# Kernel tuning notes

Measured on AMD Instinct MI355X. Metric: run time of the kernel, lower is better.

## Reference

```python
"""Hybrid conditioned decoder trunk: 4 layers.
Even layers: stick-breaking attention heads + forgetting-attention (FoX) heads as parallel head groups
(one combined input projection, concatenated heads, one output projection).
Odd layers: multi-scale causal pooling mixer (PoolFormer style, 4 channel groups with windows 2/4/8/16).
Every layer: causal depthwise-conv gated MLP channel mixer. Pre-RMSNorm with adaLN shift/scale/gate from c.
Inputs: x (BATCH, SEQ, D_MODEL), c (BATCH, D_MODEL), plus parameters. Output: (BATCH, SEQ, D_MODEL).
"""
import jax, jax.numpy as jnp
from jax import lax

D_MODEL = 2048
BATCH = 4
SEQ = 2048
DEPTH = 4

HEAD_DIM = 128
N_HEADS = D_MODEL // HEAD_DIM
N_SB_HEADS = N_HEADS // 2
N_FOX_HEADS = N_HEADS - N_SB_HEADS
Q_BLOCK = 128
POOL_WINDOWS = (2, 4, 8, 16)
N_POOL_GROUPS = len(POOL_WINDOWS)
POOL_GROUP = D_MODEL // N_POOL_GROUPS
D_FF = ((int(8 * D_MODEL / 3) + 255) // 256) * 256
CONV_WIDTH = 3
N_MOD = 6
EPS = 1e-6
N_ATTN_LAYERS = (DEPTH + 1) // 2
N_POOL_LAYERS = DEPTH // 2


def rms_norm(x, gain):
    xf = x.astype(jnp.float32)
    y = xf * lax.rsqrt(jnp.mean(xf * xf, axis=-1, keepdims=True) + EPS)
    return (y * gain.astype(jnp.float32)).astype(x.dtype)


def modulate(h, shift, scale):
    return h * (1.0 + scale[:, None, :]) + shift[:, None, :]


def attention_mixer(h, w_in, b_forget, w_out):
    """Heads [0, N_SB_HEADS): stick-breaking; heads [N_SB_HEADS, N_HEADS): forgetting attention."""
    B, S, D = h.shape
    proj = h @ w_in
    qkv = proj[..., :3 * D].reshape(B, S, 3, N_HEADS, HEAD_DIM)
    q = qkv[:, :, 0].transpose(0, 2, 1, 3)
    k = qkv[:, :, 1].transpose(0, 2, 1, 3)
    v = qkv[:, :, 2].transpose(0, 2, 1, 3)
    f_logit = proj[..., 3 * D:].astype(jnp.float32) + b_forget.astype(jnp.float32)
    F = jnp.cumsum(jax.nn.log_sigmoid(f_logit), axis=1).transpose(0, 2, 1)
    nb = S // Q_BLOCK
    q_blocks = q.reshape(B, N_HEADS, nb, Q_BLOCK, HEAD_DIM).transpose(2, 0, 1, 3, 4)
    F_blocks = F.reshape(B, N_FOX_HEADS, nb, Q_BLOCK).transpose(2, 0, 1, 3)
    starts = jnp.arange(nb, dtype=jnp.int32) * Q_BLOCK
    s_idx = jnp.arange(S)
    v_sb, v_fx = v[:, :N_SB_HEADS], v[:, N_SB_HEADS:]
    scale = HEAD_DIM ** -0.5

    def block(args):
        qb, Fq, start = args
        t_idx = start + jnp.arange(Q_BLOCK)
        z = jnp.einsum('bhqd,bhkd->bhqk', qb, k).astype(jnp.float32) * scale
        z_sb, z_fx = z[:, :N_SB_HEADS], z[:, N_SB_HEADS:]
        strict = s_idx[None, :] < t_idx[:, None]
        log_rest = jnp.where(strict, jax.nn.log_sigmoid(-z_sb), 0.0)
        log_after = lax.cumsum(log_rest, axis=3, reverse=True) - log_rest
        w_sb = jnp.where(strict, jnp.exp(jax.nn.log_sigmoid(z_sb) + log_after), 0.0)
        o_sb = jnp.einsum('bhqk,bhkd->bhqd', w_sb.astype(v.dtype), v_sb)
        causal = s_idx[None, :] <= t_idx[:, None]
        logits = z_fx + Fq[..., :, None] - F[:, :, None, :]
        p = jax.nn.softmax(jnp.where(causal, logits, -jnp.inf), axis=-1)
        o_fx = jnp.einsum('bhqk,bhkd->bhqd', p.astype(v.dtype), v_fx)
        return jnp.concatenate([o_sb, o_fx], axis=1)

    out = lax.map(block, (q_blocks, F_blocks, starts))
    out = out.transpose(1, 0, 3, 2, 4).reshape(B, S, D)
    return out @ w_out


def pool_mixer(h, w_pool, pool_scale):
    """Per channel group g: trailing mean over POOL_WINDOWS[g] positions minus token, group linear map, channel scale."""
    B, S, D = h.shape
    hf = h.astype(jnp.float32).reshape(B, S, N_POOL_GROUPS, POOL_GROUP)
    cs = jnp.cumsum(hf, axis=1)
    pos = jnp.arange(S)
    diffs = []
    for g, w in enumerate(POOL_WINDOWS):
        c_g = cs[:, :, g]
        lagged = jnp.pad(c_g, ((0, 0), (w, 0), (0, 0)))[:, :S]
        count = jnp.minimum(pos + 1, w).astype(jnp.float32)[None, :, None]
        diffs.append((c_g - lagged) / count - hf[:, :, g])
    d = jnp.stack(diffs, axis=2).astype(h.dtype)
    y = jnp.einsum('bsgc,gce->bsge', d, w_pool).reshape(B, S, D)
    return y * pool_scale


def conv_ffn(h, w_up, conv_w, conv_b, w_down):
    S = h.shape[1]
    u = h @ w_up
    up = jnp.pad(u, ((0, 0), (CONV_WIDTH - 1, 0), (0, 0)))
    y = conv_b
    for i in range(CONV_WIDTH):
        y = y + up[:, i:i + S] * conv_w[i]
    a, g = jnp.split(y, 2, axis=-1)
    return (jax.nn.silu(g) * a) @ w_down


def setup_inputs(seed: int = 0) -> dict:
    key = jax.random.key(seed)
    ks = jax.random.split(key, 16)
    n = jax.random.normal
    D, F2 = D_MODEL, 2 * D_FF
    return {
        "x": n(ks[0], (BATCH, SEQ, D), jnp.float32),
        "c": n(ks[1], (BATCH, D), jnp.float32),
        "w_mod": n(ks[2], (DEPTH, D, N_MOD * D), jnp.float32) * (0.5 * D ** -0.5),
        "b_mod": n(ks[3], (DEPTH, N_MOD * D), jnp.float32) * 0.02,
        "norm_gain": 1.0 + 0.1 * n(ks[4], (DEPTH, 2, D), jnp.float32),
        "w_attn_in": n(ks[5], (N_ATTN_LAYERS, D, 3 * D + N_FOX_HEADS), jnp.float32) * D ** -0.5,
        "b_forget": jax.random.uniform(ks[6], (N_ATTN_LAYERS, N_FOX_HEADS), jnp.float32, 1.0, 4.0),
        "w_attn_out": n(ks[7], (N_ATTN_LAYERS, D, D), jnp.float32) * D ** -0.5,
        "w_pool": n(ks[8], (N_POOL_LAYERS, N_POOL_GROUPS, POOL_GROUP, POOL_GROUP), jnp.float32) * POOL_GROUP ** -0.5,
        "pool_scale": 1.0 + 0.1 * n(ks[9], (N_POOL_LAYERS, D), jnp.float32),
        "w_up": n(ks[10], (DEPTH, D, F2), jnp.float32) * D ** -0.5,
        "conv_w": n(ks[11], (DEPTH, CONV_WIDTH, F2), jnp.float32) * CONV_WIDTH ** -0.5,
        "conv_b": n(ks[12], (DEPTH, F2), jnp.float32) * 0.02,
        "w_down": n(ks[13], (DEPTH, D_FF, D), jnp.float32) * D_FF ** -0.5,
        "final_gain": 1.0 + 0.1 * n(ks[14], (D,), jnp.float32),
    }


def reference(x, c, w_mod, b_mod, norm_gain, w_attn_in, b_forget, w_attn_out, w_pool, pool_scale,
              w_up, conv_w, conv_b, w_down, final_gain):
    cond = jax.nn.silu(c)
    for l in range(DEPTH):
        mod = cond @ w_mod[l] + b_mod[l]
        sh1, sc1, g1, sh2, sc2, g2 = jnp.split(mod, N_MOD, axis=-1)
        h = modulate(rms_norm(x, norm_gain[l, 0]), sh1, sc1)
        i = l // 2
        if l % 2 == 0:
            y = attention_mixer(h, w_attn_in[i], b_forget[i], w_attn_out[i])
        else:
            y = pool_mixer(h, w_pool[i], pool_scale[i])
        x = x + g1[:, None, :] * y
        h = modulate(rms_norm(x, norm_gain[l, 1]), sh2, sc2)
        x = x + g2[:, None, :] * conv_ffn(h, w_up[l], conv_w[l], conv_b[l], w_down[l])
    return rms_norm(x, final_gain)
```

## Files before the change

kernel.hip:

```cpp
#include <hip/hip_runtime.h>
#include <cstdio>
#include <cstdint>

#ifndef MK_N_LAUNCHES
#define MK_N_LAUNCHES 1
#endif

constexpr int BATCH = 4, SEQ = 2048, DM = 2048, DEPTH = 4, NH = 16, HD = 128, NSB = 8, NFX = 8;
constexpr int M = BATCH * SEQ;
constexpr int DFF = 5632, F2 = 2 * DFF;
constexpr int NQKV = 3 * DM;
constexpr int NIN = NQKV + NFX;
constexpr int NMOD = 6 * DM;
constexpr float EPS = 1e-6f;
constexpr float LOG2E = 1.4426950408889634f;
constexpr float ATT_SCALE = 0.08838834764831845f;
constexpr float SB_EXIT = 1e-24f;

namespace pg8 {
#define PG8_LAS __attribute__((address_space(3)))
typedef unsigned short bf16_t;
typedef short bf16x8 __attribute__((ext_vector_type(8)));
typedef float f32x4 __attribute__((ext_vector_type(4)));
typedef unsigned u32x4 __attribute__((ext_vector_type(4)));
constexpr int BM = 256, BK = 64, HALF = 128, HTB = HALF * BK * 2, STAGE_BYTES = 8 * HTB, NXCD = 8, WGM = 8;

__host__ __device__ __forceinline__ int lds_byte(int r, int c) { const int st = (r >> 4) * 2 + (c >> 5), rr = r & 15, cc = c & 31, ob = rr * 64 + cc * 2; return st * 1024 + (ob ^ (((ob >> 9) & 1) << 5)); }
__host__ __device__ __forceinline__ void stage_rc(int b, int& R, int& C) { const int st = b / 1024, sb = b % 1024, swz = sb ^ (((sb >> 9) & 1) << 5); R = (st >> 1) * 16 + swz / 64; C = (st & 1) * 32 + (swz % 64) / 2; }
__host__ __device__ __forceinline__ int perm32(int rho) { const int n = rho >> 4, i = rho & 15; return 8 * (i >> 2) + 4 * n + (i & 3); }

struct Unit { int pm, pn; };
struct Gemm { const bf16_t* A; const bf16_t* Bt; int M, N, K, lda, grouped; };

struct StaticOrder {
    int nM, nN, nwg, G, c;
    __host__ __device__ void init(int M_, int N_, int G_, int c_) { nM = M_ / BM; nN = N_ / BM; nwg = nM * nN; G = G_; c = c_; }
    __host__ __device__ bool next(int i, Unit& u) const {
        const long L = (long)i * G + c; if (L >= nwg) return false;
        int wgid = (int)L; { const int q = nwg / NXCD, r = nwg % NXCD, xcd = wgid % NXCD, off = wgid / NXCD; wgid = (xcd < r ? xcd * (q + 1) : r * (q + 1) + (xcd - r) * q) + off; }
        const int nig = WGM * nN, gid = wgid / nig, fm = gid * WGM, gsz = (nM - fm) < WGM ? (nM - fm) : WGM;
        u.pm = fm + ((wgid % nig) % gsz); u.pn = (wgid % nig) / gsz; return true;
    }
    __device__ __forceinline__ void a_ready(const Unit&) const {}
    __device__ __forceinline__ void done(const Unit&) const {}
};

__device__ __forceinline__ unsigned cvt_pk_bf16(float lo, float hi) { unsigned r; asm volatile("v_cvt_pk_bf16_f32 %0, %1, %2" : "=v"(r) : "v"(lo), "v"(hi)); return r; }

struct EpiBf16 {
    static constexpr bool PERM = true, AFTER_DRAIN = false;
    bf16_t* O; int ldc; int split_cols; size_t split_stride;
    __device__ __forceinline__ void operator()(const f32x4 (&acc)[2][2][4][2], const Unit& u, int wr, int wc, int fr, int fq) const {
        const int row0 = u.pm * BM + wr * 64 + fr; int colt = u.pn * BM; bf16_t* base = O;
        if (split_cols) { const int t = colt / split_cols; base += (size_t)t * split_stride; colt -= t * split_cols; }
        const int col0 = colt + wc * 32 + 8 * fq;
#pragma unroll
        for (int ai = 0; ai < 2; ++ai)
#pragma unroll
            for (int m = 0; m < 4; ++m) { bf16_t* rowp = base + (size_t)(row0 + ai * HALF + m * 16) * ldc + col0;
#pragma unroll
                for (int bj = 0; bj < 2; ++bj) { const f32x4 v0 = acc[ai][bj][m][0], v1 = acc[ai][bj][m][1];
                    u32x4 w; w.x = cvt_pk_bf16(v0[0], v0[1]); w.y = cvt_pk_bf16(v0[2], v0[3]); w.z = cvt_pk_bf16(v1[0], v1[1]); w.w = cvt_pk_bf16(v1[2], v1[3]);
                    *(u32x4*)(rowp + bj * HALF) = w; } }
    }
};
struct EpiResid {
    static constexpr bool PERM = false, AFTER_DRAIN = false;
    const float* xin; float* xout; const float* gate; const float* pscale;
    __device__ __forceinline__ void operator()(const f32x4 (&acc)[2][2][4][2], const Unit& u, int wr, int wc, int fr, int fq) const {
        const int row0 = u.pm * BM + wr * 64 + fr, col0 = u.pn * BM + wc * 32 + 4 * fq; const int b = u.pm >> 3;
        f32x4 gv[2][2];
#pragma unroll
        for (int bj = 0; bj < 2; ++bj)
#pragma unroll
            for (int n = 0; n < 2; ++n) { gv[bj][n] = *(const f32x4*)(gate + (size_t)b * NMOD + col0 + bj * HALF + n * 16);
                if (pscale) gv[bj][n] = gv[bj][n] * *(const f32x4*)(pscale + col0 + bj * HALF + n * 16); }
#pragma unroll
        for (int ai = 0; ai < 2; ++ai)
#pragma unroll
            for (int m = 0; m < 4; ++m) { const size_t off = (size_t)(row0 + ai * HALF + m * 16) * DM + col0;
#pragma unroll
                for (int bj = 0; bj < 2; ++bj)
#pragma unroll
                    for (int n = 0; n < 2; ++n) { const f32x4 xv = *(const f32x4*)(xin + off + bj * HALF + n * 16);
                        *(f32x4*)(xout + off + bj * HALF + n * 16) = xv + gv[bj][n] * acc[ai][bj][m][n]; }
                asm volatile("" ::: "memory"); }
    }
};

template <class Epi, class Sched, bool ALIGN_EPI = false, bool SP2 = false>
__device__ __forceinline__ void gemm_phase(PG8_LAS unsigned char* lds, const Gemm g, const Sched& S, const Epi& E, const int tid) {
    const int wid = __builtin_amdgcn_readfirstlane(tid >> 6), lane = tid & 63, wr = wid >> 2, wc = wid & 3, fr = lane & 15, fq = lane >> 4;
    const int K = g.K, nt = K / BK, lda = g.lda;
    unsigned voffA[2], voffB[2];
#pragma unroll
    for (int i = 0; i < 2; ++i) { int R, C; stage_rc(tid * 16 + i * 8192, R, C); const int Rb = Epi::PERM ? ((R & ~31) + perm32(R & 31)) : R;
        voffA[i] = (unsigned)(R * lda + C) * 2u; voffB[i] = (unsigned)(Rb * K + C) * 2u; }
    const size_t kstep = (size_t)(BK * 2);
    const size_t hstepA = (size_t)HALF * lda * 2, hstepB = (size_t)HALF * K * 2;
    const size_t tstepA = 2 * hstepA, tstepB = 2 * hstepB;
    const unsigned ldsw = (unsigned)wid * 1024u;
    const int aoff = lds_byte(wr * 64 + fr, fq * 8), boff = lds_byte(wc * 32 + fr, fq * 8);
#define PG8_UA(u) ((const char*)g.A + (size_t)(u).pm * tstepA + (g.grouped ? (size_t)((u).pn >> 1) * (size_t)K * 2 : (size_t)0))
#define PG8_UB(u) ((const char*)g.Bt + (size_t)(u).pn * tstepB)
#define PG8_SA(b, h) (((b) * 2 + (h)) * HTB)
#define PG8_SB(b, h) ((4 + (b) * 2 + (h)) * HTB)
#define PG8_STAGE(bufoff, gbase, voff) do { _Pragma("unroll") for (int _i = 0; _i < 2; ++_i) \
        __builtin_amdgcn_global_load_lds((const unsigned*)((const char*)(gbase) + (voff)[_i]), (PG8_LAS unsigned*)(lds + (bufoff) + ldsw + _i * 8192), 16, 0, 0); } while (0)
#define PG8_LDA(dst, b, h) do { _Pragma("unroll") for (int m = 0; m < 4; ++m) _Pragma("unroll") for (int k = 0; k < 2; ++k) dst[m][k] = *(const PG8_LAS bf16x8*)(lds + PG8_SA(b, h) + aoff + m * 2048 + k * 1024); } while (0)
#define PG8_LDB(dst, b, h) do { _Pragma("unroll") for (int n = 0; n < 2; ++n) _Pragma("unroll") for (int k = 0; k < 2; ++k) dst[n][k] = *(const PG8_LAS bf16x8*)(lds + PG8_SB(b, h) + boff + n * 2048 + k * 1024); } while (0)
#define PG8_MMA(ai, bj, At, Bt) do { __builtin_amdgcn_s_setprio(1); _Pragma("unroll") for (int m = 0; m < 4; ++m) _Pragma("unroll") for (int n = 0; n < 2; ++n) _Pragma("unroll") for (int k = 0; k < 2; ++k) \
        acc[ai][bj][m][n] = __builtin_amdgcn_mfma_f32_16x16x32_bf16(Bt[n][k], At[m][k], acc[ai][bj][m][n], 0, 0, 0); __builtin_amdgcn_s_setprio(0); } while (0)
#define PG8_WAIT_V(n) asm volatile("s_waitcnt vmcnt(" #n ")" ::: "memory")
#define PG8_WAIT_L(n) asm volatile("s_waitcnt lgkmcnt(" #n ")" ::: "memory")
#define PG8_BAR __builtin_amdgcn_s_barrier()
#define PG8_SCHED __builtin_amdgcn_sched_barrier(0)
    Unit cur, nxt; int ui = 0;
    if (!S.next(0, cur)) return;
    f32x4 acc[2][2][4][2];
#pragma unroll
    for (int a = 0; a < 2; ++a)
#pragma unroll
        for (int b = 0; b < 2; ++b)
#pragma unroll
            for (int m = 0; m < 4; ++m)
#pragma unroll
                for (int n = 0; n < 2; ++n) acc[a][b][m][n] = (f32x4){0.f, 0.f, 0.f, 0.f};
    bf16x8 At[4][2], B0[2][2], B1[2][2];
    const char* cA = PG8_UA(cur); const char* cB = PG8_UB(cur);
    S.a_ready(cur);
    if constexpr (SP2) {
        PG8_STAGE(PG8_SB(0, 0), cB, voffB); PG8_STAGE(PG8_SB(0, 1), cB + hstepB, voffB); PG8_STAGE(PG8_SA(0, 0), cA, voffA); PG8_STAGE(PG8_SA(0, 1), cA + hstepA, voffA);
        if (wr == 1) PG8_BAR;
        PG8_WAIT_V(2); PG8_BAR;
        PG8_STAGE(PG8_SB(1, 0), cB + kstep, voffB); PG8_STAGE(PG8_SA(1, 0), cA + kstep, voffA); PG8_STAGE(PG8_SB(1, 1), cB + hstepB + kstep, voffB);
        PG8_WAIT_V(6); PG8_BAR;
    } else {
        PG8_STAGE(PG8_SB(0, 0), cB, voffB); PG8_STAGE(PG8_SA(0, 0), cA, voffA); PG8_STAGE(PG8_SB(0, 1), cB + hstepB, voffB); PG8_STAGE(PG8_SA(0, 1), cA + hstepA, voffA);
        if (wr == 1) PG8_BAR;
        PG8_WAIT_V(4); PG8_BAR;
        PG8_STAGE(PG8_SB(1, 0), cB + kstep, voffB); PG8_STAGE(PG8_SA(1, 0), cA + kstep, voffA); PG8_STAGE(PG8_SB(1, 1), cB + hstepB + kstep, voffB);
        PG8_WAIT_V(6); PG8_BAR;
    }
    for (;;) {
        const bool has_next = S.next(ui + 1, nxt);
        const char* nA = has_next ? PG8_UA(nxt) : cA; const char* nB = has_next ? PG8_UB(nxt) : cB;
        for (int t = 0; t < nt; t += 2) {
            const bool last = (t == nt - 2);
            const char* a1 = cA + (size_t)(t + 1) * kstep;
            const char* a2 = last ? nA : cA + (size_t)(t + 2) * kstep; const char* b2 = last ? nB : cB + (size_t)(t + 2) * kstep;
            const char* a3 = a2 + kstep; const char* b3 = b2 + kstep;
            if (last && has_next) S.a_ready(nxt);
            if constexpr (SP2) {
            PG8_LDB(B0, 0, 0); PG8_LDB(B1, 0, 1); PG8_SCHED; PG8_LDA(At, 0, 0); PG8_STAGE(PG8_SA(1, 1), a1 + hstepA, voffA);
            PG8_WAIT_V(8); PG8_WAIT_L(0); PG8_BAR; PG8_MMA(0, 0, At, B0); PG8_MMA(0, 1, At, B1); PG8_BAR; PG8_SCHED;
            PG8_LDA(At, 0, 1); PG8_STAGE(PG8_SB(0, 0), b2, voffB); PG8_STAGE(PG8_SB(0, 1), b2 + hstepB, voffB); PG8_STAGE(PG8_SA(0, 0), a2, voffA);
            PG8_WAIT_V(8); PG8_WAIT_L(0); PG8_BAR; PG8_MMA(1, 0, At, B0); PG8_MMA(1, 1, At, B1); PG8_BAR; PG8_SCHED;
            PG8_LDB(B0, 1, 0); PG8_LDB(B1, 1, 1); PG8_SCHED; PG8_LDA(At, 1, 0); PG8_STAGE(PG8_SA(0, 1), a2 + hstepA, voffA);
            PG8_WAIT_V(8); PG8_WAIT_L(0); PG8_BAR; PG8_MMA(0, 0, At, B0); PG8_MMA(0, 1, At, B1); PG8_BAR; PG8_SCHED;
            PG8_LDA(At, 1, 1); PG8_STAGE(PG8_SB(1, 0), b3, voffB); PG8_STAGE(PG8_SB(1, 1), b3 + hstepB, voffB); PG8_STAGE(PG8_SA(1, 0), a3, voffA);
            PG8_WAIT_V(8); PG8_WAIT_L(0); PG8_BAR; PG8_MMA(1, 0, At, B0); PG8_MMA(1, 1, At, B1); PG8_BAR; PG8_SCHED;
            } else {
            PG8_LDB(B0, 0, 0); PG8_SCHED; PG8_LDA(At, 0, 0); PG8_STAGE(PG8_SA(1, 1), a1 + hstepA, voffA);
            PG8_WAIT_L(8); PG8_BAR; PG8_WAIT_L(0); PG8_MMA(0, 0, At, B0); PG8_BAR; PG8_SCHED;
            PG8_LDB(B1, 0, 1); PG8_STAGE(PG8_SB(0, 0), b2, voffB);
            PG8_BAR; PG8_WAIT_L(0); PG8_MMA(0, 1, At, B1); PG8_BAR;
            PG8_LDA(At, 0, 1); PG8_STAGE(PG8_SA(0, 0), a2, voffA);
            PG8_BAR; PG8_WAIT_L(0); PG8_MMA(1, 0, At, B0); PG8_BAR; PG8_SCHED;
            PG8_STAGE(PG8_SB(0, 1), b2 + hstepB, voffB);
            PG8_WAIT_V(6); PG8_BAR; PG8_MMA(1, 1, At, B1); PG8_BAR;
            PG8_LDB(B0, 1, 0); PG8_SCHED; PG8_LDA(At, 1, 0); PG8_STAGE(PG8_SA(0, 1), a2 + hstepA, voffA);
            PG8_WAIT_L(8); PG8_BAR; PG8_WAIT_L(0); PG8_MMA(0, 0, At, B0); PG8_BAR; PG8_SCHED;
            PG8_LDB(B1, 1, 1); PG8_STAGE(PG8_SB(1, 0), b3, voffB);
            PG8_BAR; PG8_WAIT_L(0); PG8_MMA(0, 1, At, B1); PG8_BAR;
            PG8_LDA(At, 1, 1); PG8_STAGE(PG8_SA(1, 0), a3, voffA);
            PG8_BAR; PG8_WAIT_L(0); PG8_MMA(1, 0, At, B0); PG8_BAR; PG8_SCHED;
            PG8_STAGE(PG8_SB(1, 1), b3 + hstepB, voffB);
            PG8_WAIT_V(6); PG8_BAR; PG8_MMA(1, 1, At, B1); PG8_BAR;
            }
        }
        if constexpr (ALIGN_EPI) { if (wr == 0) PG8_BAR; }
        if constexpr (!Epi::AFTER_DRAIN) { E(acc, cur, wr, wc, fr, fq); S.done(cur); }
        if (!has_next) break;
#pragma unroll
        for (int a = 0; a < 2; ++a)
#pragma unroll
            for (int b = 0; b < 2; ++b)
#pragma unroll
                for (int m = 0; m < 4; ++m)
#pragma unroll
                    for (int n = 0; n < 2; ++n) acc[a][b][m][n] = (f32x4){0.f, 0.f, 0.f, 0.f};
        cur = nxt; cA = nA; cB = nB; ++ui;
        if constexpr (ALIGN_EPI) { if (wr == 1) PG8_BAR; }
    }
    PG8_WAIT_V(0);
    if constexpr (!ALIGN_EPI) { if (wr == 0) PG8_BAR; }
    PG8_BAR;
#undef PG8_UA
#undef PG8_UB
#undef PG8_SA
#undef PG8_SB
#undef PG8_STAGE
#undef PG8_LDA
#undef PG8_LDB
#undef PG8_MMA
#undef PG8_WAIT_V
#undef PG8_WAIT_L
#undef PG8_BAR
#undef PG8_SCHED
}
}

#define GAS __attribute__((address_space(1)))
#define LAS __attribute__((address_space(3)))
typedef unsigned short bf16;
typedef unsigned v4u __attribute__((ext_vector_type(4)));
typedef unsigned v2u __attribute__((ext_vector_type(2)));
typedef float f32x4 __attribute__((ext_vector_type(4)));
typedef float f32x16 __attribute__((ext_vector_type(16)));
typedef short bf16x8 __attribute__((ext_vector_type(8)));
typedef short s16x4 __attribute__((ext_vector_type(4)));
typedef GAS unsigned gu32;
#define RLX_AGENT __ATOMIC_RELAXED, __HIP_MEMORY_SCOPE_AGENT
#define LDS_WAIT() asm volatile("s_waitcnt lgkmcnt(0)" ::: "memory")
#define VM_WAIT() asm volatile("s_waitcnt vmcnt(0)" ::: "memory")
__device__ __forceinline__ unsigned pk2(float lo, float hi) { unsigned r; asm volatile("v_cvt_pk_bf16_f32 %0, %1, %2" : "=v"(r) : "v"(lo), "v"(hi)); return r; }
__device__ __forceinline__ float bflo(unsigned w) { return __uint_as_float(w << 16); }
__device__ __forceinline__ float bfhi(unsigned w) { return __uint_as_float(w & 0xffff0000u); }

#define XB_TMO      128
#define XB_XCNT(j)  (256  + 64 * (j))
#define XB_XSUB(j)  (1280 + 64 * (j))
#define XB_XGEN(j)  (2304 + 64 * (j))
#define XB_TOP      3328
#define XB_TOPGEN   3392
#define XCD_BAR_WORDS 3456
#define XB_SPIN_CAP (1u << 18)
__device__ __forceinline__ unsigned xb_ld(unsigned* p)              { return __hip_atomic_load(p, __ATOMIC_RELAXED, __HIP_MEMORY_SCOPE_AGENT); }
__device__ __forceinline__ unsigned xb_add(unsigned* p, unsigned v) { return __hip_atomic_fetch_add(p, v, __ATOMIC_RELAXED, __HIP_MEMORY_SCOPE_AGENT); }
__device__ __forceinline__ unsigned xb_xcc_id() { return (unsigned)__builtin_amdgcn_s_getreg((3 << 11) | 20) & 0xFu; }
#define XB_SPIN(cond, bar) do { unsigned _sp = 0; while (cond) { __builtin_amdgcn_s_sleep(1); \
    if ((++_sp & 255u) == 0u) { if (xb_ld(&(bar)[XB_TMO])) break; if (_sp > XB_SPIN_CAP) { atomicAdd(&(bar)[XB_TMO], 1u); break; } } } } while (0)
struct XcdBarrier { unsigned* bar; unsigned x; volatile LAS unsigned* st; };
__device__ __forceinline__ XcdBarrier xcd_barrier_post(unsigned* bar, volatile LAS unsigned* st) {
    XcdBarrier b; b.bar = bar; b.x = xb_xcc_id(); b.st = st;
    if (threadIdx.x == 0) (void)xb_add(&bar[XB_XCNT(b.x)], 1u);
    return b;
}
__device__ __forceinline__ void xcd_barrier_complete(unsigned* bar, unsigned x, unsigned& nloc, unsigned& nx) {
    const unsigned G = gridDim.x * gridDim.y * gridDim.z;
    unsigned sum, cnt, mine, sp = 0u;
    for (;;) {
        sum = 0u; cnt = 0u; mine = 0u;
#pragma unroll
        for (unsigned j = 0; j < 16; ++j) { const unsigned c = xb_ld(&bar[XB_XCNT(j)]); sum += c; cnt += (c > 0u) ? 1u : 0u; mine = (j == x) ? c : mine; }
        if (sum == G) break;
        __builtin_amdgcn_s_sleep(1);
        if ((++sp & 255u) == 0u) { if (xb_ld(&bar[XB_TMO])) break; if (sp > XB_SPIN_CAP) { atomicAdd(&bar[XB_TMO], 1u); break; } }
    }
    nloc = mine > 0u ? mine : 1u; nx = cnt > 0u ? cnt : 1u;
}
__device__ __forceinline__ void xcd_barrier(const XcdBarrier& b) {
    asm volatile("s_waitcnt vmcnt(0)" ::: "memory");
    __syncthreads();
    if (threadIdx.x == 0) {
        unsigned* bar = b.bar;
        __builtin_amdgcn_s_waitcnt(0);
        unsigned nloc = b.st[0], nx = b.st[1];
        if (nloc == 0u) { xcd_barrier_complete(bar, b.x, nloc, nx); b.st[0] = nloc; b.st[1] = nx; }
        const unsigned old = xb_add(&bar[XB_XSUB(b.x)], 1u);
        const unsigned gen = old / nloc;
        if (old + 1u == (gen + 1u) * nloc) {
            __builtin_amdgcn_fence(__ATOMIC_RELEASE, "agent");
            asm volatile("s_waitcnt vmcnt(0)" ::: "memory");
            const unsigned og = xb_add(&bar[XB_TOP], 1u);
            const unsigned tg = og / nx;
            if (og + 1u == (tg + 1u) * nx) xb_add(&bar[XB_TOPGEN], 1u);
            else XB_SPIN(xb_ld(&bar[XB_TOPGEN]) == tg, bar);
            __builtin_amdgcn_fence(__ATOMIC_ACQUIRE, "agent");
            xb_add(&bar[XB_XGEN(b.x)], 1u);
            asm volatile("s_waitcnt vmcnt(0)" ::: "memory");
        } else {
            XB_SPIN(xb_ld(&bar[XB_XGEN(b.x)]) == gen, bar);
            __builtin_amdgcn_fence(__ATOMIC_ACQUIRE, "agent");
            asm volatile("s_waitcnt vmcnt(0)" ::: "memory");
        }
    }
    __syncthreads();
}

constexpr size_t MiB = 1u << 20;
constexpr size_t WS_CTL = 0, CTL_ZERO_BYTES = 1 * MiB;
constexpr size_t WS_MOD = 1 * MiB;
constexpr size_t WS_RSTD = 2 * MiB;
constexpr size_t WS_FLOG = 3 * MiB;
constexpr size_t WS_MODP = 4 * MiB;
constexpr size_t WS_WIN = 32 * MiB;
constexpr size_t WS_WOUT = 80 * MiB;
constexpr size_t WS_WPOOL = 96 * MiB;
constexpr size_t WS_WUP = 100 * MiB;
constexpr size_t WS_WDOWN = 276 * MiB;
constexpr size_t WS_H = 364 * MiB;
constexpr size_t WS_Q = 396 * MiB, WS_K = 428 * MiB, WS_V = 460 * MiB;
constexpr size_t WS_AO = 492 * MiB;
constexpr size_t WS_U = 524 * MiB;
constexpr size_t WS_ACT = 700 * MiB;
constexpr size_t WS_END = 788 * MiB;
constexpr int CW_BAR = 4096;
constexpr int CW_QUEUE = 16384;

constexpr int SCR_BYTES = 133120;
constexpr int MISC_OFF = SCR_BYTES;
constexpr int LDS_BYTES = 147456;
constexpr int NWAVES = 8;


struct Args { const float* in[15]; float* out; unsigned char* ws; int ph_lo, ph_hi; };
enum { I_X = 0, I_C, I_WMOD, I_BMOD, I_GAIN, I_WIN, I_BF, I_WOUT, I_WPOOL, I_PSCALE, I_WUP, I_CONVW, I_CONVB, I_WDOWN, I_FGAIN };
__device__ __forceinline__ int opaque_zero() { int z = 0; asm volatile("" : "+s"(z)); return z; }
__device__ __forceinline__ int opaque_v(int v) { asm volatile("" : "+v"(v)); return v; }
__device__ __forceinline__ int opaque_s(int v) { asm volatile("" : "+s"(v)); return v; }
#define ARG_IN(k) (args.in[(k) + zz])
#define ARG_OUT() ((&args.out)[zz])
#define ARG_WS() ((&args.ws)[zz])
#define PHASE_LOCALS const int zz = opaque_zero(); const int tid = opaque_v((int)threadIdx.x), bid = opaque_s((int)blockIdx.x), lane = tid & 63, wave = __builtin_amdgcn_readfirstlane(tid >> 6), G = gridDim.x; unsigned char* const ws = ARG_WS(); (void)lane; (void)wave; (void)G; (void)ws; (void)bid

__device__ __forceinline__ float wave_sum(float v) {
#pragma unroll
    for (int o = 1; o < 64; o <<= 1) v += __shfl_xor(v, o);
    return v;
}
__device__ __forceinline__ float silu_f(float v) { return v / (1.f + __expf(-v)); }

__device__ __forceinline__ void transpose_tile(const float* W, int ldw, int K, bf16* WT, int k0, int n0, LAS float* scr, int lane) {
    const int kq = lane >> 4, nc = (lane & 15) * 4;
    f32x4 v[16];
#pragma unroll
    for (int i = 0; i < 16; ++i) v[i] = *(const GAS f32x4*)(W + (size_t)(k0 + 4 * i + kq) * ldw + n0 + nc);
#pragma unroll
    for (int i = 0; i < 16; ++i) { LAS float* s = scr + (4 * i + kq) * 65 + nc; s[0] = v[i].x; s[1] = v[i].y; s[2] = v[i].z; s[3] = v[i].w; }
    LDS_WAIT(); asm volatile("" ::: "memory");
    const int c = lane & 7, nr = lane >> 3;
#pragma unroll
    for (int j = 0; j < 8; ++j) { const int n = nr + 8 * j; const LAS float* s = scr + (8 * c) * 65 + n;
        v4u o; o.x = pk2(s[0 * 65], s[1 * 65]); o.y = pk2(s[2 * 65], s[3 * 65]); o.z = pk2(s[4 * 65], s[5 * 65]); o.w = pk2(s[6 * 65], s[7 * 65]);
        *(GAS v4u*)(WT + (size_t)(n0 + n) * K + k0 + 8 * c) = o; }
    LDS_WAIT(); asm volatile("" ::: "memory");
}
__device__ __forceinline__ void p0_prologue(const Args& args, LAS unsigned char* lds) {
    PHASE_LOCALS;
    LAS float* scr = (LAS float*)(lds + wave * 16640);
    const int gw = bid * NWAVES + wave, NGW = G * NWAVES;
    constexpr int MOD_ITEMS = DEPTH * 32 * (NMOD / 256);
    float* modp = (float*)(ws + WS_MODP);
    { const float* c_in = ARG_IN(I_C); const float* w_mod = ARG_IN(I_WMOD);
    for (int it = gw; it < MOD_ITEMS; it += NGW) {
        const int l = it / (32 * 48), rem = it % (32 * 48), kc = rem / 48, nb = rem % 48;
        const int k0 = kc * 64, n = nb * 256 + lane * 4;
        { f32x4 cb;
          cb.x = silu_f(c_in[0 * DM + k0 + lane]); cb.y = silu_f(c_in[1 * DM + k0 + lane]); cb.z = silu_f(c_in[2 * DM + k0 + lane]); cb.w = silu_f(c_in[3 * DM + k0 + lane]);
          *(LAS f32x4*)(scr + 4 * lane) = cb; }
        LDS_WAIT(); asm volatile("" ::: "memory");
        f32x4 acc[4] = {};
        const float* wp = w_mod + ((size_t)l * DM + k0) * NMOD + n;
#pragma unroll 16
        for (int kk = 0; kk < 64; ++kk) {
            const f32x4 w = *(const GAS f32x4*)(wp + (size_t)kk * NMOD);
            const f32x4 s = *(const LAS f32x4*)(scr + 4 * kk);
            acc[0] = acc[0] + w * s.x; acc[1] = acc[1] + w * s.y; acc[2] = acc[2] + w * s.z; acc[3] = acc[3] + w * s.w;
        }
        LDS_WAIT(); asm volatile("" ::: "memory");
#pragma unroll
        for (int b = 0; b < 4; ++b) *(GAS f32x4*)(modp + (((size_t)kc * DEPTH + l) * BATCH + b) * NMOD + n) = acc[b];
    } }
    constexpr int T_IN = (DM / 64) * (NQKV / 64), T_OUT = (DM / 64) * (DM / 64), T_POOL = 8 * 8, T_UP = (DM / 64) * (F2 / 64), T_DOWN = (DFF / 64) * (DM / 64);
    constexpr int E0 = 2 * T_IN, E1 = E0 + 2 * T_OUT, E2 = E1 + 8 * T_POOL, E3 = E2 + 4 * T_UP, T_ALL = E3 + 4 * T_DOWN;
    for (int it = gw; it < T_ALL; it += NGW) {
        const float* W; bf16* WT; int ldw, K, N, r;
        if (it < E0)      { const int i = it / T_IN;  r = it % T_IN;  W = ARG_IN(I_WIN) + (size_t)i * DM * NIN;  ldw = NIN; K = DM;  N = NQKV; WT = (bf16*)(ws + WS_WIN) + (size_t)i * NQKV * DM; }
        else if (it < E1) { const int q = it - E0, i = q / T_OUT;  r = q % T_OUT;  W = ARG_IN(I_WOUT) + (size_t)i * DM * DM;  ldw = DM;  K = DM;  N = DM;   WT = (bf16*)(ws + WS_WOUT) + (size_t)i * DM * DM; }
        else if (it < E2) { const int q = it - E1, i = q / T_POOL; r = q % T_POOL; W = ARG_IN(I_WPOOL) + (size_t)i * 512 * 512; ldw = 512; K = 512; N = 512;  WT = (bf16*)(ws + WS_WPOOL) + (size_t)i * 512 * 512; }
        else if (it < E3) { const int q = it - E2, i = q / T_UP;   r = q % T_UP;   W = ARG_IN(I_WUP) + (size_t)i * DM * F2;    ldw = F2;  K = DM;  N = F2;   WT = (bf16*)(ws + WS_WUP) + (size_t)i * F2 * DM; }
        else              { const int q = it - E3, i = q / T_DOWN; r = q % T_DOWN; W = ARG_IN(I_WDOWN) + (size_t)i * DFF * DM; ldw = DM;  K = DFF; N = DM;   WT = (bf16*)(ws + WS_WDOWN) + (size_t)i * DM * DFF; }
        const int nb = N / 64;
        transpose_tile(W, ldw, K, WT, (r / nb) * 64, (r % nb) * 64, scr, lane);
    }
}
__device__ __forceinline__ void p0b_modreduce(const Args& args) {
    PHASE_LOCALS;
    const float* modp = (const float*)(ws + WS_MODP); float* mod = (float*)(ws + WS_MOD); const float* b_mod = ARG_IN(I_BMOD);
    constexpr int TOT4 = DEPTH * BATCH * NMOD / 4;
    for (int i = bid * 512 + tid; i < TOT4; i += G * 512) {
        const int e = i * 4, l = e / (BATCH * NMOD), n = e % NMOD;
        f32x4 s = *(const GAS f32x4*)(b_mod + (size_t)l * NMOD + n);
#pragma unroll 8
        for (int kc = 0; kc < 32; ++kc) s = s + *(const GAS f32x4*)(modp + (size_t)kc * (DEPTH * BATCH * NMOD) + e);
        *(GAS f32x4*)(mod + e) = s;
    }
}

template <int MODE>
__device__ __forceinline__ void norm_phase(const Args& args, LAS unsigned char* lds, int l) {
    PHASE_LOCALS;
    const int li = l >> 1;
    const float* x = (l == 0 && MODE < 2) ? ARG_IN(I_X) : (const float*)ARG_OUT();
    const float* gain = (MODE == 3) ? ARG_IN(I_FGAIN) : ARG_IN(I_GAIN) + (size_t)(l * 2 + (MODE == 2 ? 1 : 0)) * DM;
    const float* modl = (const float*)(ws + WS_MOD) + (size_t)l * BATCH * NMOD;
    const int shift_off = (MODE == 2) ? 3 * DM : 0;
    LAS float* wg = (LAS float*)lds;
    if (MODE == 0) {
        const float* wgate = ARG_IN(I_WIN) + (size_t)li * DM * NIN;
        __syncthreads();
        for (int i = tid; i < DM * NFX; i += 512) { const int k = i >> 3, j = i & 7; wg[j * DM + k] = wgate[(size_t)k * NIN + NQKV + j]; }
        __syncthreads();
    }
    const int gw = bid * NWAVES + wave, NGW = G * NWAVES;
    bf16* Hb = (bf16*)(ws + WS_H); float* rstd_o = (float*)(ws + WS_RSTD); float* flog = (float*)(ws + WS_FLOG);
    for (int rb = gw; rb < M / 4; rb += NGW) {
        const int m0 = rb * 4, b = m0 / SEQ;
        f32x4 gv[8], sh[8];
        if (MODE != 1) {
#pragma unroll
            for (int j = 0; j < 8; ++j) { const int cidx = (lane + 64 * j) * 4;
                gv[j] = *(const GAS f32x4*)(gain + cidx);
                if (MODE != 3) { const f32x4 sc = *(const GAS f32x4*)(modl + (size_t)b * NMOD + shift_off + DM + cidx); gv[j] = gv[j] * (sc + 1.0f);
                                 sh[j] = *(const GAS f32x4*)(modl + (size_t)b * NMOD + shift_off + cidx); } }
        }
        for (int rr = 0; rr < 4; ++rr) {
            const int m = m0 + rr;
            const GAS f32x4* xr = (const GAS f32x4*)(x + (size_t)m * DM) + lane;
            f32x4 v[8]; float ss = 0.f;
#pragma unroll
            for (int j = 0; j < 8; ++j) { v[j] = xr[64 * j]; ss += (v[j].x * v[j].x + v[j].y * v[j].y) + (v[j].z * v[j].z + v[j].w * v[j].w); }
            const float rstd = 1.0f / sqrtf(wave_sum(ss) * (1.0f / DM) + EPS);
            if (MODE == 1) { if (lane == 0) rstd_o[m] = rstd; continue; }
            if (MODE == 3) {
                GAS f32x4* o = (GAS f32x4*)(ARG_OUT() + (size_t)m * DM) + lane;
#pragma unroll
                for (int j = 0; j < 8; ++j) o[64 * j] = v[j] * rstd * gv[j];
                continue;
            }
#pragma unroll
            for (int j = 0; j < 8; ++j) v[j] = v[j] * rstd * gv[j] + sh[j];
            GAS v2u* o8 = (GAS v2u*)(Hb + (size_t)m * DM) + lane;
#pragma unroll
            for (int j = 0; j < 8; ++j) { v2u w; w.x = pk2(v[j].x, v[j].y); w.y = pk2(v[j].z, v[j].w); o8[64 * j] = w; }
            if (MODE == 0) {
                float g8[8];
#pragma unroll
                for (int q = 0; q < 8; ++q) { float a = 0.f;
#pragma unroll
                    for (int j = 0; j < 8; ++j) { const f32x4 w = *(const LAS f32x4*)(wg + q * DM + (lane + 64 * j) * 4); a += (v[j].x * w.x + v[j].y * w.y) + (v[j].z * w.z + v[j].w * w.w); }
                    g8[q] = wave_sum(a); }
                if (lane < 8) { float f = 0.f;
#pragma unroll
                    for (int q = 0; q < 8; ++q) f = (lane == q) ? g8[q] : f;
                    f += ARG_IN(I_BF)[li * NFX + lane];
                    const float ls = fminf(f, 0.f) - log1pf(expf(-fabsf(f)));
                    flog[((size_t)b * NFX + lane) * SEQ + (m - b * SEQ)] = ls; }
            }
        }
    }
}

__device__ __forceinline__ void pooldiff_phase(const Args& args, int l) {
    PHASE_LOCALS;
    const float* x = (const float*)ARG_OUT();
    const float* gain = ARG_IN(I_GAIN) + (size_t)(l * 2) * DM;
    const float* modl = (const float*)(ws + WS_MOD) + (size_t)l * BATCH * NMOD;
    const int gw = bid * NWAVES + wave, NGW = G * NWAVES;
    const float* rstd = (const float*)(ws + WS_RSTD); bf16* Hb = (bf16*)(ws + WS_H);
    for (int it = gw; it < (M / 16) * 4; it += NGW) {
        const int grp = it & 3, chunk = it >> 2, t0 = chunk * 16, b = t0 / SEQ, tp0 = t0 - b * SEQ;
        const int w = 2 << grp;
        const int col = grp * 512 + lane * 8;
        f32x4 g0 = *(const GAS f32x4*)(gain + col), g1 = *(const GAS f32x4*)(gain + col + 4);
        g0 = g0 * (*(const GAS f32x4*)(modl + (size_t)b * NMOD + DM + col) + 1.0f); g1 = g1 * (*(const GAS f32x4*)(modl + (size_t)b * NMOD + DM + col + 4) + 1.0f);
        f32x4 s0 = {0.f, 0.f, 0.f, 0.f}, s1 = {0.f, 0.f, 0.f, 0.f};
        int tstart = tp0 - w; if (tstart < 0) tstart = 0;
        for (int tp = tstart; tp < tp0; ++tp) { const size_t m = (size_t)b * SEQ + tp; const float r = rstd[m];
            s0 = s0 + *(const GAS f32x4*)(x + m * DM + col) * r; s1 = s1 + *(const GAS f32x4*)(x + m * DM + col + 4) * r; }
        for (int i = 0; i < 16; ++i) { const int tp = tp0 + i; const size_t m = (size_t)b * SEQ + tp; const float r = rstd[m];
            const f32x4 y0 = *(const GAS f32x4*)(x + m * DM + col) * r, y1 = *(const GAS f32x4*)(x + m * DM + col + 4) * r;
            s0 = s0 + y0; s1 = s1 + y1;
            if (tp >= w) { const size_t mo = m - w; const float ro = rstd[mo];
                s0 = s0 - *(const GAS f32x4*)(x + mo * DM + col) * ro; s1 = s1 - *(const GAS f32x4*)(x + mo * DM + col + 4) * ro; }
            const float inv = 1.0f / (float)((tp + 1 < w) ? (tp + 1) : w);
            const f32x4 d0 = (s0 * inv - y0) * g0, d1 = (s1 * inv - y1) * g1;
            v4u o; o.x = pk2(d0.x, d0.y); o.y = pk2(d0.z, d0.w); o.z = pk2(d1.x, d1.y); o.w = pk2(d1.z, d1.w);
            *(GAS v4u*)(Hb + m * DM + col) = o; }
    }
}

__device__ __forceinline__ void convgate_phase(const Args& args, int l) {
    PHASE_LOCALS;
    const float* cw = ARG_IN(I_CONVW) + (size_t)l * 3 * F2; const float* cb = ARG_IN(I_CONVB) + (size_t)l * F2;
    const int gw = bid * NWAVES + wave, NGW = G * NWAVES;
    const bf16* U = (const bf16*)(ws + WS_U); bf16* A = (bf16*)(ws + WS_ACT);
    constexpr int NCB = DFF / 512;
    for (int it = gw; it < (M / 16) * NCB; it += NGW) {
        const int cbk = it % NCB, chunk = it / NCB, t0 = chunk * 16, tp0 = t0 % SEQ;
        const int col = cbk * 512 + lane * 8;
        float wa[3][8], wgt[3][8], ba[8], bg[8];
#pragma unroll
        for (int i = 0; i < 3; ++i) {
            const f32x4 a0 = *(const GAS f32x4*)(cw + (size_t)i * F2 + col), a1 = *(const GAS f32x4*)(cw + (size_t)i * F2 + col + 4);
            const f32x4 b0 = *(const GAS f32x4*)(cw + (size_t)i * F2 + DFF + col), b1 = *(const GAS f32x4*)(cw + (size_t)i * F2 + DFF + col + 4);
            wa[i][0] = a0.x; wa[i][1] = a0.y; wa[i][2] = a0.z; wa[i][3] = a0.w; wa[i][4] = a1.x; wa[i][5] = a1.y; wa[i][6] = a1.z; wa[i][7] = a1.w;
            wgt[i][0] = b0.x; wgt[i][1] = b0.y; wgt[i][2] = b0.z; wgt[i][3] = b0.w; wgt[i][4] = b1.x; wgt[i][5] = b1.y; wgt[i][6] = b1.z; wgt[i][7] = b1.w; }
        { const f32x4 a0 = *(const GAS f32x4*)(cb + col), a1 = *(const GAS f32x4*)(cb + col + 4), b0 = *(const GAS f32x4*)(cb + DFF + col), b1 = *(const GAS f32x4*)(cb + DFF + col + 4);
          ba[0] = a0.x; ba[1] = a0.y; ba[2] = a0.z; ba[3] = a0.w; ba[4] = a1.x; ba[5] = a1.y; ba[6] = a1.z; ba[7] = a1.w;
          bg[0] = b0.x; bg[1] = b0.y; bg[2] = b0.z; bg[3] = b0.w; bg[4] = b1.x; bg[5] = b1.y; bg[6] = b1.z; bg[7] = b1.w; }
        v4u pa2 = {0u, 0u, 0u, 0u}, pa1 = {0u, 0u, 0u, 0u}, pg2 = {0u, 0u, 0u, 0u}, pg1 = {0u, 0u, 0u, 0u};
        if (tp0 >= 2) { const bf16* r2 = U + (size_t)(t0 - 2) * F2 + col; const bf16* r1 = U + (size_t)(t0 - 1) * F2 + col;
            pa2 = *(const GAS v4u*)r2; pg2 = *(const GAS v4u*)(r2 + DFF); pa1 = *(const GAS v4u*)r1; pg1 = *(const GAS v4u*)(r1 + DFF); }
#pragma unroll 4
        for (int i = 0; i < 16; ++i) {
            const bf16* r0 = U + (size_t)(t0 + i) * F2 + col;
            const v4u ca = *(const GAS v4u*)r0, cg = *(const GAS v4u*)(r0 + DFF);
            unsigned ow[4];
#pragma unroll
            for (int q = 0; q < 4; ++q) {
                const float ya0 = ba[2 * q] + wa[0][2 * q] * bflo(pa2[q]) + wa[1][2 * q] * bflo(pa1[q]) + wa[2][2 * q] * bflo(ca[q]);
                const float ya1 = ba[2 * q + 1] + wa[0][2 * q + 1] * bfhi(pa2[q]) + wa[1][2 * q + 1] * bfhi(pa1[q]) + wa[2][2 * q + 1] * bfhi(ca[q]);
                const float yg0 = bg[2 * q] + wgt[0][2 * q] * bflo(pg2[q]) + wgt[1][2 * q] * bflo(pg1[q]) + wgt[2][2 * q] * bflo(cg[q]);
                const float yg1 = bg[2 * q + 1] + wgt[0][2 * q + 1] * bfhi(pg2[q]) + wgt[1][2 * q + 1] * bfhi(pg1[q]) + wgt[2][2 * q + 1] * bfhi(cg[q]);
                ow[q] = pk2(silu_f(yg0) * ya0, silu_f(yg1) * ya1); }
            v4u o; o.x = ow[0]; o.y = ow[1]; o.z = ow[2]; o.w = ow[3];
            *(GAS v4u*)(A + (size_t)(t0 + i) * DFF + col) = o;
            pa2 = pa1; pa1 = ca; pg2 = pg1; pg1 = cg;
        }
    }
}

namespace att {
constexpr int KVBLK = 64, QBLK = 32, QB = 256, SHM_V = KVBLK * HD * 2, SHM_K = KVBLK * HD * 2;
constexpr int OFF_V = 0, OFF_K = 2 * SHM_V, OFF_FS = 65536, OFF_WS = OFF_FS + 8192, OFF_FLAGS = OFF_WS + 2048, OFF_SCAN = OFF_FLAGS + 64, ATT_LDS = OFF_SCAN + 64;
#define KSWZ(row, colB) ((row) * 256 + ((colB) ^ (((row) & 7) << 4)))
#define SBAR() __builtin_amdgcn_sched_barrier(0)
__device__ __forceinline__ int v_st(int k, int c) { const int kk = (k & ~0xC) | ((k & 4) << 1) | ((k & 8) >> 1); return ((kk >> 3) * 4 + (c >> 5)) * 512 + ((kk & 7) * 32 + (c & 31)) * 2; }
__device__ __forceinline__ int v_rd_base(int lane) { return ((lane & 3) << 3) | (((lane >> 2) & 3) << 6) | (((lane >> 4) & 1) << 5) | (((lane >> 5) & 1) << 8); }
constexpr int v_rd_off(int d0, int ks, int half) { return d0 * 512 + ks * 4096 + half * 2048; }
__device__ __forceinline__ int crow(int r, int hi) { return (r & 3) + 8 * (r >> 2) + 4 * hi; }
__device__ __forceinline__ unsigned cvtpk(float lo, float hi) { unsigned r; asm volatile("v_cvt_pk_bf16_f32 %0, %1, %2" : "=v"(r) : "v"(lo), "v"(hi)); return r; }

__device__ __forceinline__ void qkt(f32x16& p0, f32x16& p1, const LAS unsigned char* kbase, int r32, int hi, const bf16x8* qr) {
    p0 = f32x16{}; p1 = f32x16{};
    const LAS unsigned char* kb[4];
#pragma unroll
    for (int dd = 0; dd < 4; ++dd) kb[dd] = kbase + KSWZ(r32, (dd * 16 + hi * 8) * 2);
#pragma unroll
    for (int d0 = 0; d0 < 8; ++d0) { const LAS unsigned char* a = kb[d0 & 3] + (d0 >> 2) * 128;
        const bf16x8 b0 = *(const LAS bf16x8*)a;
        const bf16x8 b1 = *(const LAS bf16x8*)(a + 32 * 256);
        p0 = __builtin_amdgcn_mfma_f32_32x32x16_bf16(b0, qr[d0], p0, 0, 0, 0);
        p1 = __builtin_amdgcn_mfma_f32_32x32x16_bf16(b1, qr[d0], p1, 0, 0, 0); }
}
__device__ __forceinline__ void pv_tile(f32x16* o, unsigned vb0, bf16x8 pa0, bf16x8 pa1, bf16x8 pa2, bf16x8 pa3) {
#define TRRD(dst, off) asm volatile("ds_read_b64_tr_b16 %0, %1 offset:%2" : "=&v"(dst) : "v"(vb0), "i"(off) : "memory")
#define PV_D0(d0) do { s16x4 l0, l1, l2, l3, h0, h1, h2, h3; constexpr int b_ = v_rd_off(d0, 0, 0); \
        TRRD(l0, b_); TRRD(h0, b_ + 2048); TRRD(l1, b_ + 4096); TRRD(h1, b_ + 6144); TRRD(l2, b_ + 8192); TRRD(h2, b_ + 10240); TRRD(l3, b_ + 12288); TRRD(h3, b_ + 14336); \
        asm volatile("s_waitcnt lgkmcnt(0)" ::: "memory"); SBAR(); \
        o[d0] = __builtin_amdgcn_mfma_f32_32x32x16_bf16(pa0, (bf16x8){l0[0], l0[1], l0[2], l0[3], h0[0], h0[1], h0[2], h0[3]}, o[d0], 0, 0, 0); \
        o[d0] = __builtin_amdgcn_mfma_f32_32x32x16_bf16(pa1, (bf16x8){l1[0], l1[1], l1[2], l1[3], h1[0], h1[1], h1[2], h1[3]}, o[d0], 0, 0, 0); \
        o[d0] = __builtin_amdgcn_mfma_f32_32x32x16_bf16(pa2, (bf16x8){l2[0], l2[1], l2[2], l2[3], h2[0], h2[1], h2[2], h2[3]}, o[d0], 0, 0, 0); \
        o[d0] = __builtin_amdgcn_mfma_f32_32x32x16_bf16(pa3, (bf16x8){l3[0], l3[1], l3[2], l3[3], h3[0], h3[1], h3[2], h3[3]}, o[d0], 0, 0, 0); } while (0)
    PV_D0(0); PV_D0(1); PV_D0(2); PV_D0(3);
#undef PV_D0
#undef TRRD
}
#define PK4(P, B_, OUT) do { unsigned a0 = cvtpk(P[B_+0], P[B_+1]), a1 = cvtpk(P[B_+2], P[B_+3]); \
        unsigned b0 = cvtpk(P[B_+4], P[B_+5]), b1 = cvtpk(P[B_+6], P[B_+7]); \
        auto r0 = __builtin_amdgcn_permlane32_swap(a0, b0, false, false); auto r1 = __builtin_amdgcn_permlane32_swap(a1, b1, false, false); \
        v4u w = {r0[0], r1[0], r0[1], r1[1]}; OUT = __builtin_bit_cast(bf16x8, w); } while (0)

template <bool FOX>
__device__ __forceinline__ void unit(LAS unsigned char* lds, const bf16* Q, const bf16* K, const bf16* V, bf16* O, const float* flog_bh, int b, int h, int qb, const int tid) {
    const int wid = __builtin_amdgcn_readfirstlane(tid >> 6), lane = tid & 63, r32 = lane & 31, hi = lane >> 5;
    const size_t rowbase = (size_t)b * SEQ;
    const int P0 = qb * QB, qlo = P0 + wid * QBLK, tpos = qlo + r32;
    LAS float* Fs = (LAS float*)(lds + OFF_FS);
    LAS float* wsf = (LAS float*)(lds + OFF_WS) + wid * 64; LAS float* li_l = wsf; LAS float* al_l = wsf + 32;
    volatile LAS int* flags = (volatile LAS int*)(lds + OFF_FLAGS);
    LAS float* scanp = (LAS float*)(lds + OFF_SCAN);
    const unsigned ldsb = (unsigned)(uintptr_t)lds;
    __syncthreads();
    if (FOX) {
        f32x4 v = *(const GAS f32x4*)(flog_bh + 4 * tid);
        v.y += v.x; v.z += v.y; v.w += v.z;
        float inc = v.w;
#pragma unroll
        for (int o = 1; o < 64; o <<= 1) { const float t = __shfl_up(inc, o); if (lane >= o) inc += t; }
        if (lane == 63) scanp[wid] = inc;
        __syncthreads();
        float off = inc - v.w;
#pragma unroll
        for (int w = 0; w < 8; ++w) off += (w < wid) ? scanp[w] : 0.f;
        *(LAS f32x4*)(Fs + 4 * tid) = (v + off) * LOG2E;
    }
    bf16x8 qr[8];
    { const bf16* qp = Q + (rowbase + tpos) * DM + h * HD + hi * 8;
#pragma unroll
      for (int d0 = 0; d0 < 8; ++d0) qr[d0] = *(const GAS bf16x8*)(qp + d0 * 16); }
    const int sr = tid >> 4, sc = (tid & 15) * 8;
    const unsigned vst0 = v_st(sr, sc), vst1 = v_st(32 + sr, sc), kws = KSWZ(sr, sc * 2);
    const bf16* Kh = K + rowbase * DM + h * HD + sc; const bf16* Vh = V + rowbase * DM + h * HD + sc;
    const unsigned vrd = ldsb + OFF_V + v_rd_base(lane);
    bf16x8 st_k0, st_k1, st_v0, st_v1;
#define SLOAD(k0) do { st_k0 = *(const GAS bf16x8*)(Kh + (size_t)((k0) + sr) * DM); st_k1 = *(const GAS bf16x8*)(Kh + (size_t)((k0) + 32 + sr) * DM); \
                       st_v0 = *(const GAS bf16x8*)(Vh + (size_t)((k0) + sr) * DM); st_v1 = *(const GAS bf16x8*)(Vh + (size_t)((k0) + 32 + sr) * DM); } while (0)
#define SWRITE(bf) do { *(LAS bf16x8*)(lds + OFF_K + (bf) * SHM_K + kws) = st_k0; *(LAS bf16x8*)(lds + OFF_K + (bf) * SHM_K + kws + 32 * 256) = st_k1; \
                        *(LAS bf16x8*)(lds + OFF_V + (bf) * SHM_V + vst0) = st_v0; *(LAS bf16x8*)(lds + OFF_V + (bf) * SHM_V + vst1) = st_v1; } while (0)
    int jt = (P0 + QB - 1) / KVBLK;
    SLOAD(jt * KVBLK); VM_WAIT(); SWRITE(0);
    __syncthreads();
    f32x16 o[4] = {};
    float m_reg = -1e30f, l_reg = 0.f, R = 1.0f;
    const float Ft2 = FOX ? Fs[tpos] : 0.f;
    constexpr float C2 = LOG2E * ATT_SCALE;
    int buf = 0, it = 0; bool wdone = false;
    for (;;) {
        const int kb = jt * KVBLK;
        const bool more = jt > 0;
        if (more) SLOAD(kb - KVBLK);
        const bool act = FOX ? (kb <= qlo + QBLK - 1) : (kb <= qlo + QBLK - 2 && !wdone);
        if (act) {
            f32x16 p0, p1;
            qkt(p0, p1, lds + OFF_K + buf * SHM_K, r32, hi, qr);
            bf16x8 pa0, pa1, pa2, pa3;
            if (FOX) {
#pragma unroll
                for (int g = 0; g < 4; ++g) { const f32x4 f0 = *(const LAS f32x4*)(Fs + kb + 8 * g + 4 * hi), f1 = *(const LAS f32x4*)(Fs + kb + 32 + 8 * g + 4 * hi);
#pragma unroll
                    for (int e = 0; e < 4; ++e) { p0[4 * g + e] = fmaf(p0[4 * g + e], C2, Ft2 - f0[e]); p1[4 * g + e] = fmaf(p1[4 * g + e], C2, Ft2 - f1[e]); } }
                if (kb + KVBLK - 1 > qlo) {
                    const float NEG = -__builtin_inff(); const int dq = tpos - kb - 4 * hi;
#pragma unroll
                    for (int r = 0; r < 16; ++r) { const int c = (r & 3) + 8 * (r >> 2); if (c > dq) p0[r] = NEG; if (c + 32 > dq) p1[r] = NEG; }
                }
                float pmax = p0[0];
#pragma unroll
                for (int r = 1; r < 16; ++r) pmax = fmaxf(pmax, p0[r]);
#pragma unroll
                for (int r = 0; r < 16; ++r) pmax = fmaxf(pmax, p1[r]);
                { auto rr = __builtin_amdgcn_permlane32_swap(__float_as_uint(pmax), __float_as_uint(pmax), false, false); pmax = fmaxf(__uint_as_float(rr[0]), __uint_as_float(rr[1])); }
                const float mn = fmaxf(m_reg, pmax); const float alpha = __builtin_amdgcn_exp2f(m_reg - mn); m_reg = mn;
                float ps = 0.f;
#pragma unroll
                for (int r = 0; r < 16; ++r) { p0[r] = __builtin_amdgcn_exp2f(p0[r] - mn); p1[r] = __builtin_amdgcn_exp2f(p1[r] - mn); ps += p0[r] + p1[r]; }
                { auto rr = __builtin_amdgcn_permlane32_swap(__float_as_uint(ps), __float_as_uint(ps), false, false); ps = __uint_as_float(rr[0]) + __uint_as_float(rr[1]); }
                l_reg = l_reg * alpha + ps;
                if (__any(alpha < 1.f)) { if (hi == 0) al_l[r32] = alpha; LDS_WAIT();
#pragma unroll
                    for (int r = 0; r < 16; ++r) { const float a = al_l[crow(r, hi)];
#pragma unroll
                        for (int d_ = 0; d_ < 4; ++d_) o[d_][r] *= a; } }
            } else {
                const int dq = tpos - kb - 4 * hi;
                const bool needmask = (kb + KVBLK - 1 >= qlo);
#pragma unroll
                for (int r = 0; r < 16; ++r) { const int c = (r & 3) + 8 * (r >> 2);
                    const float u0 = __builtin_amdgcn_exp2f(fminf(p0[r] * C2, 115.f)), u1 = __builtin_amdgcn_exp2f(fminf(p1[r] * C2, 115.f));
                    float r0 = __builtin_amdgcn_rcpf(1.0f + u0), r1 = __builtin_amdgcn_rcpf(1.0f + u1);
                    if (needmask) { if (c >= dq) r0 = 1.0f; if (c + 32 >= dq) r1 = 1.0f; }
                    p0[r] = r0; p1[r] = r1; }
                float og[8], pg[8];
#pragma unroll
                for (int i = 0; i < 4; ++i) { og[i] = (p0[4 * i] * p0[4 * i + 1]) * (p0[4 * i + 2] * p0[4 * i + 3]); og[4 + i] = (p1[4 * i] * p1[4 * i + 1]) * (p1[4 * i + 2] * p1[4 * i + 3]); }
#pragma unroll
                for (int i = 0; i < 8; ++i) { auto rr = __builtin_amdgcn_permlane32_swap(__float_as_uint(og[i]), __float_as_uint(og[i]), false, false);
                    pg[i] = hi ? __uint_as_float(rr[0]) : __uint_as_float(rr[1]); }
                float Srun = R;
#pragma unroll
                for (int j = 7; j >= 0; --j) {
                    const float ex = hi ? Srun : Srun * pg[j];
                    Srun = Srun * og[j] * pg[j];
                    if (j >= 4) { const int i = j - 4; const float e3 = ex, e2 = e3 * p1[4 * i + 3], e1 = e2 * p1[4 * i + 2], e0 = e1 * p1[4 * i + 1];
                        p1[4 * i] = (1.0f - p1[4 * i]) * e0; p1[4 * i + 1] = (1.0f - p1[4 * i + 1]) * e1; p1[4 * i + 2] = (1.0f - p1[4 * i + 2]) * e2; p1[4 * i + 3] = (1.0f - p1[4 * i + 3]) * e3; }
                    else { const int i = j; const float e3 = ex, e2 = e3 * p0[4 * i + 3], e1 = e2 * p0[4 * i + 2], e0 = e1 * p0[4 * i + 1];
                        p0[4 * i] = (1.0f - p0[4 * i]) * e0; p0[4 * i + 1] = (1.0f - p0[4 * i + 1]) * e1; p0[4 * i + 2] = (1.0f - p0[4 * i + 2]) * e2; p0[4 * i + 3] = (1.0f - p0[4 * i + 3]) * e3; }
                }
                R = Srun;
                wdone = __all(R < SB_EXIT);
            }
            PK4(p0, 0, pa0); PK4(p0, 8, pa1); PK4(p1, 0, pa2); PK4(p1, 8, pa3);
            pv_tile(o, vrd + buf * SHM_V, pa0, pa1, pa2, pa3);
        }
        if (!FOX) { if (lane == 0) flags[(it & 1) * 8 + wid] = wdone ? 1 : 0; }
        if (more) { VM_WAIT(); SWRITE(buf ^ 1); }
        __syncthreads();
        if (!more) break;
        if (!FOX) { int alld = 1;
#pragma unroll
            for (int w = 0; w < 8; ++w) alld &= flags[(it & 1) * 8 + w];
            if (alld) break; }
        buf ^= 1; --jt; ++it;
    }
#undef SLOAD
#undef SWRITE
    float rli[16];
    if (FOX) { if (hi == 0) li_l[r32] = l_reg; LDS_WAIT();
#pragma unroll
        for (int r = 0; r < 16; ++r) rli[r] = __builtin_amdgcn_rcpf(li_l[crow(r, hi)]); }
    bf16* Ow = O + (rowbase + qlo) * DM + h * HD;
#pragma unroll
    for (int r = 0; r < 16; ++r) { const int orow = crow(r, hi);
#pragma unroll
        for (int d0 = 0; d0 < 4; ++d0) { const float v = FOX ? o[d0][r] * rli[r] : o[d0][r];
            const float vn = __shfl_xor(v, 1);
            if ((r32 & 1) == 0) *(GAS unsigned*)(Ow + (size_t)orow * DM + d0 * 32 + r32) = cvtpk(v, vn); } }
}
#undef PK4
}

__device__ __forceinline__ void attention_phase(const Args& args, LAS unsigned char* lds, int li) {
    PHASE_LOCALS;
    volatile LAS unsigned* MISC = (volatile LAS unsigned*)(lds + MISC_OFF);
    const bf16* Q = (const bf16*)(ws + WS_Q); const bf16* K = (const bf16*)(ws + WS_K); const bf16* V = (const bf16*)(ws + WS_V); bf16* O = (bf16*)(ws + WS_AO);
    const float* flog = (const float*)(ws + WS_FLOG);
    gu32* head = (gu32*)(ws + WS_CTL) + CW_QUEUE + 64 * li;
    for (;;) {
        __syncthreads();
        if (tid == 0) MISC[16] = __hip_atomic_fetch_add(head, 1u, RLX_AGENT);
        __syncthreads();
        const int item = (int)MISC[16];
        if (item >= 512) break;
        const int fox = item < 256 ? 1 : 0, r = item & 255, qb = 7 - (r >> 5), bh = r & 31, b = bh >> 3, h = (bh & 7) + (fox ? NSB : 0);
        if (fox) att::unit<true>(lds, Q, K, V, O, flog + ((size_t)b * NFX + (h - NSB)) * SEQ, b, h, qb, tid);
        else att::unit<false>(lds, Q, K, V, O, flog, b, h, qb, tid);
    }
}

template <int KIND>
__device__ __forceinline__ void gemm_bf16_phase(const Args& args, LAS unsigned char* lds, int l) {
    PHASE_LOCALS;
    const bf16* Hb = (const bf16*)(ws + WS_H);
    if (KIND == 0) {
        pg8::Gemm g{Hb, (const bf16*)(ws + WS_WIN) + (size_t)(l >> 1) * NQKV * DM, M, NQKV, DM, DM, 0};
        pg8::StaticOrder S; S.init(M, NQKV, G, bid);
        pg8::EpiBf16 E{(bf16*)(ws + WS_Q), DM, DM, (size_t)M * DM};
        pg8::gemm_phase<pg8::EpiBf16, pg8::StaticOrder, true, true>(lds, g, S, E, tid);
    } else {
        pg8::Gemm g{Hb, (const bf16*)(ws + WS_WUP) + (size_t)l * F2 * DM, M, F2, DM, DM, 0};
        pg8::StaticOrder S; S.init(M, F2, G, bid);
        pg8::EpiBf16 E{(bf16*)(ws + WS_U), F2, 0, 0};
        pg8::gemm_phase<pg8::EpiBf16, pg8::StaticOrder, true, true>(lds, g, S, E, tid);
    }
}
__device__ __forceinline__ void gemm_resid_phase(const Args& args, LAS unsigned char* lds, int l, int kind) {
    PHASE_LOCALS;
    const int li = l >> 1;
    const float* modl = (const float*)(ws + WS_MOD) + (size_t)l * BATCH * NMOD;
    float* out = ARG_OUT();
    pg8::Gemm g; pg8::EpiResid E{out, out, modl + (kind == 2 ? 5 * DM : 2 * DM), nullptr};
    if (kind == 0) { g = pg8::Gemm{(const bf16*)(ws + WS_AO), (const bf16*)(ws + WS_WOUT) + (size_t)li * DM * DM, M, DM, DM, DM, 0}; if (l == 0) E.xin = ARG_IN(I_X); }
    else if (kind == 1) { g = pg8::Gemm{(const bf16*)(ws + WS_H), (const bf16*)(ws + WS_WPOOL) + (size_t)li * 4 * 512 * 512, M, DM, 512, DM, 1}; E.pscale = ARG_IN(I_PSCALE) + (size_t)li * DM; }
    else g = pg8::Gemm{(const bf16*)(ws + WS_ACT), (const bf16*)(ws + WS_WDOWN) + (size_t)l * DM * DFF, M, DM, DFF, DFF, 0};
    pg8::StaticOrder S; S.init(M, DM, G, bid);
    pg8::gemm_phase<pg8::EpiResid, pg8::StaticOrder, false, true>(lds, g, S, E, tid);
}

#ifndef EN_MASK
#define EN_MASK 0xffff
#endif
#define EN(b) ((EN_MASK >> (b)) & 1)
constexpr int NPHASES = 2 + DEPTH * 8 + 1;
__global__ void __launch_bounds__(NWAVES * 64, 2) fwd_kernel(Args args) {
    extern __shared__ __attribute__((aligned(16))) unsigned char lds_raw[];
    LAS unsigned char* lds = (LAS unsigned char*)lds_raw;
    volatile LAS unsigned* MISC = (volatile LAS unsigned*)(lds + MISC_OFF);
    if (threadIdx.x < 32) MISC[threadIdx.x] = 0u;
    __syncthreads();
    if (MK_N_LAUNCHES == 1) (void)xcd_barrier_post((unsigned*)(args.ws + WS_CTL) + CW_BAR, MISC + 8);
#define PH_LO() ((&args.ph_lo)[opaque_zero()])
#define PH_HI() ((&args.ph_hi)[opaque_zero()])
#define IN(k) (PH_LO() <= (k) && (k) < PH_HI())
#define SEAM(k) do { if (IN(k) && IN((k) + 1)) { XcdBarrier bb_; bb_.bar = (unsigned*)((&args.ws)[opaque_zero()] + WS_CTL) + CW_BAR; bb_.x = xb_xcc_id(); \
        bb_.st = (volatile LAS unsigned*)(lds + MISC_OFF) + 8; xcd_barrier(bb_); } } while (0)

    if (EN(0) && IN(0)) p0_prologue(args, lds);
    SEAM(0);
    if (EN(1) && IN(1)) p0b_modreduce(args);
    SEAM(1);

    for (int l = 0; l < DEPTH; ++l) {
        const int pb = 2 + l * 8; const bool attn = (l & 1) == 0;
        if (EN(2) && IN(pb + 0)) { if (attn) norm_phase<0>(args, lds, l); else norm_phase<1>(args, lds, l); }
        SEAM(pb + 0);
        if (EN(3) && IN(pb + 1)) { if (attn) gemm_bf16_phase<0>(args, lds, l); else pooldiff_phase(args, l); }
        SEAM(pb + 1);
        if (EN(4) && IN(pb + 2)) { if (attn) attention_phase(args, lds, l >> 1); }
        if (attn) SEAM(pb + 2);
        if (EN(5) && IN(pb + 3)) gemm_resid_phase(args, lds, l, attn ? 0 : 1);
        SEAM(pb + 3);
        if (EN(6) && IN(pb + 4)) norm_phase<2>(args, lds, l);
        SEAM(pb + 4);
        if (EN(7) && IN(pb + 5)) gemm_bf16_phase<1>(args, lds, l);
        SEAM(pb + 5);
        if (EN(8) && IN(pb + 6)) convgate_phase(args, l);
        SEAM(pb + 6);
        if (EN(9) && IN(pb + 7)) gemm_resid_phase(args, lds, l, 2);
        SEAM(pb + 7);
    }
    if (EN(10) && IN(NPHASES - 1)) norm_phase<3>(args, lds, 0);
#undef IN
#undef SEAM
}

extern "C" void kernel_launch(void* const* d_in, const int* in_sizes, int n_in, void* d_out, int out_size, void* d_ws, size_t ws_size, hipStream_t stream) {
    static int grid = 0;
    if (grid == 0) {
        if (n_in != 15 || in_sizes[0] != M * DM || out_size != M * DM || ws_size < WS_END) { fprintf(stderr, "kernel_launch: unexpected shapes (n_in %d, in0 %d, out %d, ws %zu)\n", n_in, n_in > 0 ? in_sizes[0] : -1, out_size, ws_size); grid = -1; return; }
        int dev = 0, cus = 0, per_cu = 0;
        if (hipGetDevice(&dev) != hipSuccess || hipDeviceGetAttribute(&cus, hipDeviceAttributeMultiprocessorCount, dev) != hipSuccess) { grid = -1; return; }
        if (hipFuncSetAttribute((const void*)fwd_kernel, hipFuncAttributeMaxDynamicSharedMemorySize, LDS_BYTES) != hipSuccess) { fprintf(stderr, "kernel_launch: hipFuncSetAttribute failed\n"); grid = -1; return; }
        if (hipOccupancyMaxActiveBlocksPerMultiprocessor(&per_cu, (const void*)fwd_kernel, NWAVES * 64, LDS_BYTES) != hipSuccess || per_cu < 1) { fprintf(stderr, "kernel_launch: occupancy query says %d\n", per_cu); }
        (void)hipGetLastError();
        grid = cus;
    }
    if (grid < 0) return;
    (void)hipMemsetAsync((char*)d_ws + WS_CTL, 0, CTL_ZERO_BYTES, stream);
    Args a{};
    for (int i = 0; i < 15; ++i) a.in[i] = (const float*)d_in[i];
    a.out = (float*)d_out; a.ws = (unsigned char*)d_ws;
#if MK_N_LAUNCHES == 1
    a.ph_lo = 0; a.ph_hi = NPHASES;
    hipLaunchKernelGGL(fwd_kernel, dim3(grid), dim3(NWAVES * 64), LDS_BYTES, stream, a);
#else
    for (int p = 0; p < NPHASES; ++p) { a.ph_lo = p; a.ph_hi = p + 1; hipLaunchKernelGGL(fwd_kernel, dim3(grid), dim3(NWAVES * 64), LDS_BYTES, stream, a); }
#endif
}
```

Before: 3.553 ms.

## Fuse causal conv-gate into up-projection epilogue and pad leading dimensions

The depthwise causal conv plus SiLU gate is folded into the epilogue of the up-projection GEMM. Halo rows are exchanged through LDS inside a tile, and tile-boundary rows are spilled to an edge buffer and fixed up at the start of the down-projection phase. This removes the separate convgate phase, its barrier and the round trip of the wide U tensor. All workspace matrices also get padded leading dimensions (+64 elements), which should reduce channel/bank conflicts. Probe hooks for skipping epilogues and running phases twice are added but default off. The risks are the extra epilogue work on DPP and LDS, and the correctness of the edge handling across tile boundaries.

New measurement: 3.352 ms. 5.7% less time.

```diff
diff --git a/kernel.hip b/kernel.hip
--- a/kernel.hip
+++ b/kernel.hip
@@ -6,12 +6,22 @@
 #define MK_N_LAUNCHES 1
 #endif
 
+#ifndef PROBE_SKIP_EPI
+#define PROBE_SKIP_EPI 0
+#endif
+#ifndef PROBE_MASK
+#define PROBE_MASK 0
+#endif
 constexpr int BATCH = 4, SEQ = 2048, DM = 2048, DEPTH = 4, NH = 16, HD = 128, NSB = 8, NFX = 8;
 constexpr int M = BATCH * SEQ;
 constexpr int DFF = 5632, F2 = 2 * DFF;
 constexpr int NQKV = 3 * DM;
 constexpr int NIN = NQKV + NFX;
 constexpr int NMOD = 6 * DM;
+constexpr int PADE = 64;
+constexpr int LDH = DM + PADE;
+constexpr int LDU = F2 + PADE, LDACT = DFF + PADE;
+constexpr int LDW = DM + PADE, LDWD = DFF + PADE, LDWP = 512 + PADE;
 constexpr float EPS = 1e-6f;
 constexpr float LOG2E = 1.4426950408889634f;
 constexpr float ATT_SCALE = 0.08838834764831845f;
@@ -30,7 +40,7 @@
 __host__ __device__ __forceinline__ int perm32(int rho) { const int n = rho >> 4, i = rho & 15; return 8 * (i >> 2) + 4 * n + (i & 3); }
 
 struct Unit { int pm, pn; };
-struct Gemm { const bf16_t* A; const bf16_t* Bt; int M, N, K, lda, grouped; };
+struct Gemm { const bf16_t* A; const bf16_t* Bt; int M, N, K, lda, ldb, grouped, b_unit_rows, b_half_rows; };
 
 struct StaticOrder {
     int nM, nN, nwg, G, c;
@@ -49,8 +59,9 @@
 
 struct EpiBf16 {
     static constexpr bool PERM = true, AFTER_DRAIN = false;
-    bf16_t* O; int ldc; int split_cols; size_t split_stride;
+    bf16_t* O; int ldc; int split_cols; size_t split_stride; int skip;
     __device__ __forceinline__ void operator()(const f32x4 (&acc)[2][2][4][2], const Unit& u, int wr, int wc, int fr, int fq) const {
+        if (skip) return;
         const int row0 = u.pm * BM + wr * 64 + fr; int colt = u.pn * BM; bf16_t* base = O;
         if (split_cols) { const int t = colt / split_cols; base += (size_t)t * split_stride; colt -= t * split_cols; }
         const int col0 = colt + wc * 32 + 8 * fq;
@@ -88,17 +99,81 @@
     }
 };
 
+
+template <int CTRL> __device__ __forceinline__ float dpp_keep(float old, float src) {
+    return __builtin_bit_cast(float, __builtin_amdgcn_update_dpp(__builtin_bit_cast(int, old), __builtin_bit_cast(int, src), CTRL, 0xf, 0xf, false)); }
+template <int CTRL> __device__ __forceinline__ float dpp_zero(float src) {
+    return __builtin_bit_cast(float, __builtin_amdgcn_update_dpp(0, __builtin_bit_cast(int, src), CTRL, 0xf, 0xf, true)); }
+struct EpiConvGate {
+    static constexpr bool PERM = true, AFTER_DRAIN = false;
+    bf16_t* ACT; int ldact; const float* cw; const float* cb; float* edge; PG8_LAS float* hal; int f2, dff;
+    __device__ __forceinline__ void operator()(const f32x4 (&acc)[2][2][4][2], const Unit& u, int wr, int wc, int fr, int fq) const {
+        const int cl = wc * 32 + 8 * fq;
+        if (fr >= 14) {
+#pragma unroll
+            for (int ai = 0; ai < 2; ++ai)
+#pragma unroll
+                for (int bj = 0; bj < 2; ++bj)
+#pragma unroll
+                    for (int n = 0; n < 2; ++n) *(PG8_LAS f32x4*)(hal + ((((ai * 2 + wr) * 2 + (fr - 14)) * 2 + bj) * 128 + cl + 4 * n)) = acc[ai][bj][3][n];
+        }
+        if (wr == 0 && fr < 2) {
+#pragma unroll
+            for (int bj = 0; bj < 2; ++bj)
+#pragma unroll
+                for (int n = 0; n < 2; ++n) *(f32x4*)(edge + (((size_t)u.pm * 4 + fr) * 2 + bj) * dff + u.pn * 128 + cl + 4 * n) = acc[0][bj][0][n];
+        }
+        if (wr == 1 && fr >= 14) {
+#pragma unroll
+            for (int bj = 0; bj < 2; ++bj)
+#pragma unroll
+                for (int n = 0; n < 2; ++n) *(f32x4*)(edge + (((size_t)u.pm * 4 + 2 + (fr - 14)) * 2 + bj) * dff + u.pn * 128 + cl + 4 * n) = acc[1][bj][3][n];
+        }
+        asm volatile("s_waitcnt lgkmcnt(0)" ::: "memory"); __builtin_amdgcn_s_barrier(); asm volatile("" ::: "memory");
+        const bool bstart = (u.pm & 7) == 0;
+#pragma unroll
+        for (int n = 0; n < 2; ++n) {
+            const int col = u.pn * 128 + cl + 4 * n;
+            const f32x4 w0a = *(const f32x4*)(cw + col), w1a = *(const f32x4*)(cw + f2 + col), w2a = *(const f32x4*)(cw + 2 * f2 + col), ba = *(const f32x4*)(cb + col);
+            const f32x4 w0g = *(const f32x4*)(cw + dff + col), w1g = *(const f32x4*)(cw + f2 + dff + col), w2g = *(const f32x4*)(cw + 2 * f2 + dff + col), bg = *(const f32x4*)(cb + dff + col);
+#pragma unroll
+            for (int ai = 0; ai < 2; ++ai)
+#pragma unroll
+                for (int m = 0; m < 4; ++m) {
+                    f32x4 pa, pg;
+                    if (m > 0) { pa = acc[ai][0][m - 1][n]; pg = acc[ai][1][m - 1][n]; }
+                    else if (wr == 1 || ai == 1) { const int sa = (wr == 1) ? ai : 0, sw = (wr == 1) ? 0 : 1;
+                        const PG8_LAS float* hp = hal + ((((sa * 2 + sw) * 2 + (fr & 1)) * 2) * 128 + cl + 4 * n);
+                        pa = *(const PG8_LAS f32x4*)hp; pg = *(const PG8_LAS f32x4*)(hp + 128); }
+                    else { pa = (f32x4){0.f, 0.f, 0.f, 0.f}; pg = pa; }
+                    const f32x4 ca = acc[ai][0][m][n], cg = acc[ai][1][m][n];
+                    float o[4];
+#pragma unroll
+                    for (int e = 0; e < 4; ++e) {
+                        const float a1 = dpp_keep<0x10F>(dpp_zero<0x111>(ca[e]), pa[e]), a2 = dpp_keep<0x10E>(dpp_zero<0x112>(ca[e]), pa[e]);
+                        const float g1 = dpp_keep<0x10F>(dpp_zero<0x111>(cg[e]), pg[e]), g2 = dpp_keep<0x10E>(dpp_zero<0x112>(cg[e]), pg[e]);
+                        const float ya = ba[e] + w0a[e] * a2 + w1a[e] * a1 + w2a[e] * ca[e];
+                        const float yg = bg[e] + w0g[e] * g2 + w1g[e] * g1 + w2g[e] * cg[e];
+                        o[e] = ya * yg * __builtin_amdgcn_rcpf(1.0f + __expf(-yg)); }
+                    const bool skip = (ai == 0) && (m == 0) && (wr == 0) && (fr < 2) && !bstart;
+                    if (!skip) { typedef unsigned u32x2 __attribute__((ext_vector_type(2))); u32x2 w; w.x = cvt_pk_bf16(o[0], o[1]); w.y = cvt_pk_bf16(o[2], o[3]);
+                        *(u32x2*)(ACT + (size_t)(u.pm * BM + ai * HALF + wr * 64 + m * 16 + fr) * ldact + col) = w; }
+                }
+        }
+    }
+};
+
 template <class Epi, class Sched, bool ALIGN_EPI = false, bool SP2 = false>
 __device__ __forceinline__ void gemm_phase(PG8_LAS unsigned char* lds, const Gemm g, const Sched& S, const Epi& E, const int tid) {
     const int wid = __builtin_amdgcn_readfirstlane(tid >> 6), lane = tid & 63, wr = wid >> 2, wc = wid & 3, fr = lane & 15, fq = lane >> 4;
-    const int K = g.K, nt = K / BK, lda = g.lda;
+    const int K = g.K, nt = K / BK, lda = g.lda, ldb = g.ldb;
     unsigned voffA[2], voffB[2];
 #pragma unroll
     for (int i = 0; i < 2; ++i) { int R, C; stage_rc(tid * 16 + i * 8192, R, C); const int Rb = Epi::PERM ? ((R & ~31) + perm32(R & 31)) : R;
-        voffA[i] = (unsigned)(R * lda + C) * 2u; voffB[i] = (unsigned)(Rb * K + C) * 2u; }
+        voffA[i] = (unsigned)(R * lda + C) * 2u; voffB[i] = (unsigned)(Rb * ldb + C) * 2u; }
     const size_t kstep = (size_t)(BK * 2);
-    const size_t hstepA = (size_t)HALF * lda * 2, hstepB = (size_t)HALF * K * 2;
-    const size_t tstepA = 2 * hstepA, tstepB = 2 * hstepB;
+    const size_t hstepA = (size_t)HALF * lda * 2, hstepB = (size_t)g.b_half_rows * ldb * 2;
+    const size_t tstepA = 2 * hstepA, tstepB = (size_t)g.b_unit_rows * ldb * 2;
     const unsigned ldsw = (unsigned)wid * 1024u;
     const int aoff = lds_byte(wr * 64 + fr, fq * 8), boff = lds_byte(wc * 32 + fr, fq * 8);
 #define PG8_UA(u) ((const char*)g.A + (size_t)(u).pm * tstepA + (g.grouped ? (size_t)((u).pn >> 1) * (size_t)K * 2 : (size_t)0))
@@ -296,26 +371,30 @@
 constexpr size_t WS_FLOG = 3 * MiB;
 constexpr size_t WS_MODP = 4 * MiB;
 constexpr size_t WS_WIN = 32 * MiB;
-constexpr size_t WS_WOUT = 80 * MiB;
-constexpr size_t WS_WPOOL = 96 * MiB;
-constexpr size_t WS_WUP = 100 * MiB;
-constexpr size_t WS_WDOWN = 276 * MiB;
-constexpr size_t WS_H = 364 * MiB;
-constexpr size_t WS_Q = 396 * MiB, WS_K = 428 * MiB, WS_V = 460 * MiB;
-constexpr size_t WS_AO = 492 * MiB;
-constexpr size_t WS_U = 524 * MiB;
-constexpr size_t WS_ACT = 700 * MiB;
-constexpr size_t WS_END = 788 * MiB;
+constexpr size_t SZ_WIN = 25 * MiB, SZ_WOUT = 17 * MiB / 2, SZ_WPOOL = 5 * MiB / 2, SZ_WUP = 46 * MiB, SZ_WDOWN = 45 * MiB / 2;
+constexpr size_t WS_WOUT = 82 * MiB;
+constexpr size_t WS_WPOOL = 99 * MiB;
+constexpr size_t WS_WUP = 104 * MiB;
+constexpr size_t WS_WDOWN = 288 * MiB;
+constexpr size_t WS_H = 378 * MiB;
+constexpr size_t WS_Q = 411 * MiB, WS_K = 444 * MiB, WS_V = 477 * MiB;
+constexpr size_t WS_AO = 510 * MiB;
+constexpr size_t WS_U = 543 * MiB;
+constexpr size_t WS_ACT = 720 * MiB;
+constexpr size_t WS_EDGE = 809 * MiB;
+constexpr size_t WS_END = 815 * MiB;
+static_assert((size_t)NQKV * LDW * 2 <= SZ_WIN && (size_t)DM * LDW * 2 <= SZ_WOUT && (size_t)2048 * LDWP * 2 <= SZ_WPOOL && (size_t)F2 * LDW * 2 <= SZ_WUP && (size_t)DM * LDWD * 2 <= SZ_WDOWN && (size_t)M * LDH * 2 <= 33 * MiB && (size_t)M * LDU * 2 <= 177 * MiB && (size_t)M * LDACT * 2 <= 89 * MiB, "ws map");
 constexpr int CW_BAR = 4096;
 constexpr int CW_QUEUE = 16384;
 
 constexpr int SCR_BYTES = 133120;
 constexpr int MISC_OFF = SCR_BYTES;
+constexpr int HALO_OFF = MISC_OFF + 1024;
 constexpr int LDS_BYTES = 147456;
 constexpr int NWAVES = 8;
 
 
-struct Args { const float* in[15]; float* out; unsigned char* ws; int ph_lo, ph_hi; };
+struct Args { const float* in[15]; float* out; unsigned char* ws; int ph_lo, ph_hi, probe, pad; };
 enum { I_X = 0, I_C, I_WMOD, I_BMOD, I_GAIN, I_WIN, I_BF, I_WOUT, I_WPOOL, I_PSCALE, I_WUP, I_CONVW, I_CONVB, I_WDOWN, I_FGAIN };
 __device__ __forceinline__ int opaque_zero() { int z = 0; asm volatile("" : "+s"(z)); return z; }
 __device__ __forceinline__ int opaque_v(int v) { asm volatile("" : "+v"(v)); return v; }
@@ -323,7 +402,7 @@
 #define ARG_IN(k) (args.in[(k) + zz])
 #define ARG_OUT() ((&args.out)[zz])
 #define ARG_WS() ((&args.ws)[zz])
-#define PHASE_LOCALS const int zz = opaque_zero(); const int tid = opaque_v((int)threadIdx.x), bid = opaque_s((int)blockIdx.x), lane = tid & 63, wave = __builtin_amdgcn_readfirstlane(tid >> 6), G = gridDim.x; unsigned char* const ws = ARG_WS(); (void)lane; (void)wave; (void)G; (void)ws; (void)bid
+#define PHASE_LOCALS const int zz = opaque_zero(); const int wave = opaque_s(wv), tid = opaque_v((int)__builtin_amdgcn_mbcnt_hi(~0u, __builtin_amdgcn_mbcnt_lo(~0u, 0u)) + 64 * wave), bid = opaque_s((int)blockIdx.x), lane = tid & 63, G = gridDim.x; unsigned char* const ws = ARG_WS(); (void)lane; (void)wave; (void)G; (void)ws; (void)bid
 
 __device__ __forceinline__ float wave_sum(float v) {
 #pragma unroll
@@ -332,7 +411,7 @@
 }
 __device__ __forceinline__ float silu_f(float v) { return v / (1.f + __expf(-v)); }
 
-__device__ __forceinline__ void transpose_tile(const float* W, int ldw, int K, bf16* WT, int k0, int n0, LAS float* scr, int lane) {
+__device__ __forceinline__ void transpose_tile(const float* W, int ldw, int ldt, bf16* WT, int k0, int n0, LAS float* scr, int lane) {
     const int kq = lane >> 4, nc = (lane & 15) * 4;
     f32x4 v[16];
 #pragma unroll
@@ -344,10 +423,10 @@
 #pragma unroll
     for (int j = 0; j < 8; ++j) { const int n = nr + 8 * j; const LAS float* s = scr + (8 * c) * 65 + n;
         v4u o; o.x = pk2(s[0 * 65], s[1 * 65]); o.y = pk2(s[2 * 65], s[3 * 65]); o.z = pk2(s[4 * 65], s[5 * 65]); o.w = pk2(s[6 * 65], s[7 * 65]);
-        *(GAS v4u*)(WT + (size_t)(n0 + n) * K + k0 + 8 * c) = o; }
+        *(GAS v4u*)(WT + (size_t)(n0 + n) * ldt + k0 + 8 * c) = o; }
     LDS_WAIT(); asm volatile("" ::: "memory");
 }
-__device__ __forceinline__ void p0_prologue(const Args& args, LAS unsigned char* lds) {
+__device__ __forceinline__ void p0_prologue(const Args& args, const int wv, LAS unsigned char* lds) {
     PHASE_LOCALS;
     LAS float* scr = (LAS float*)(lds + wave * 16640);
     const int gw = bid * NWAVES + wave, NGW = G * NWAVES;
@@ -376,17 +455,17 @@
     constexpr int T_IN = (DM / 64) * (NQKV / 64), T_OUT = (DM / 64) * (DM / 64), T_POOL = 8 * 8, T_UP = (DM / 64) * (F2 / 64), T_DOWN = (DFF / 64) * (DM / 64);
     constexpr int E0 = 2 * T_IN, E1 = E0 + 2 * T_OUT, E2 = E1 + 8 * T_POOL, E3 = E2 + 4 * T_UP, T_ALL = E3 + 4 * T_DOWN;
     for (int it = gw; it < T_ALL; it += NGW) {
-        const float* W; bf16* WT; int ldw, K, N, r;
-        if (it < E0)      { const int i = it / T_IN;  r = it % T_IN;  W = ARG_IN(I_WIN) + (size_t)i * DM * NIN;  ldw = NIN; K = DM;  N = NQKV; WT = (bf16*)(ws + WS_WIN) + (size_t)i * NQKV * DM; }
-        else if (it < E1) { const int q = it - E0, i = q / T_OUT;  r = q % T_OUT;  W = ARG_IN(I_WOUT) + (size_t)i * DM * DM;  ldw = DM;  K = DM;  N = DM;   WT = (bf16*)(ws + WS_WOUT) + (size_t)i * DM * DM; }
-        else if (it < E2) { const int q = it - E1, i = q / T_POOL; r = q % T_POOL; W = ARG_IN(I_WPOOL) + (size_t)i * 512 * 512; ldw = 512; K = 512; N = 512;  WT = (bf16*)(ws + WS_WPOOL) + (size_t)i * 512 * 512; }
-        else if (it < E3) { const int q = it - E2, i = q / T_UP;   r = q % T_UP;   W = ARG_IN(I_WUP) + (size_t)i * DM * F2;    ldw = F2;  K = DM;  N = F2;   WT = (bf16*)(ws + WS_WUP) + (size_t)i * F2 * DM; }
-        else              { const int q = it - E3, i = q / T_DOWN; r = q % T_DOWN; W = ARG_IN(I_WDOWN) + (size_t)i * DFF * DM; ldw = DM;  K = DFF; N = DM;   WT = (bf16*)(ws + WS_WDOWN) + (size_t)i * DM * DFF; }
+        const float* W; bf16* WT; int ldw, ldt, N, r;
+        if (it < E0)      { const int i = it / T_IN;  r = it % T_IN;  W = ARG_IN(I_WIN) + (size_t)i * DM * NIN;  ldw = NIN; ldt = LDW;  N = NQKV; WT = (bf16*)(ws + WS_WIN + i * SZ_WIN); }
+        else if (it < E1) { const int q = it - E0, i = q / T_OUT;  r = q % T_OUT;  W = ARG_IN(I_WOUT) + (size_t)i * DM * DM;  ldw = DM;  ldt = LDW;  N = DM;   WT = (bf16*)(ws + WS_WOUT + i * SZ_WOUT); }
+        else if (it < E2) { const int q = it - E1, i = q / T_POOL; r = q % T_POOL; W = ARG_IN(I_WPOOL) + (size_t)i * 512 * 512; ldw = 512; ldt = LDWP; N = 512;  WT = (bf16*)(ws + WS_WPOOL + (i >> 2) * SZ_WPOOL) + (size_t)(i & 3) * 512 * LDWP; }
+        else if (it < E3) { const int q = it - E2, i = q / T_UP;   r = q % T_UP;   W = ARG_IN(I_WUP) + (size_t)i * DM * F2;    ldw = F2;  ldt = LDW;  N = F2;   WT = (bf16*)(ws + WS_WUP + i * SZ_WUP); }
+        else              { const int q = it - E3, i = q / T_DOWN; r = q % T_DOWN; W = ARG_IN(I_WDOWN) + (size_t)i * DFF * DM; ldw = DM;  ldt = LDWD; N = DM;   WT = (bf16*)(ws + WS_WDOWN + i * SZ_WDOWN); }
         const int nb = N / 64;
-        transpose_tile(W, ldw, K, WT, (r / nb) * 64, (r % nb) * 64, scr, lane);
-    }
-}
-__device__ __forceinline__ void p0b_modreduce(const Args& args) {
+        transpose_tile(W, ldw, ldt, WT, (r / nb) * 64, (r % nb) * 64, scr, lane);
+    }
+}
+__device__ __forceinline__ void p0b_modreduce(const Args& args, const int wv) {
     PHASE_LOCALS;
     const float* modp = (const float*)(ws + WS_MODP); float* mod = (float*)(ws + WS_MOD); const float* b_mod = ARG_IN(I_BMOD);
     constexpr int TOT4 = DEPTH * BATCH * NMOD / 4;
@@ -400,7 +479,7 @@
 }
 
 template <int MODE>
-__device__ __forceinline__ void norm_phase(const Args& args, LAS unsigned char* lds, int l) {
+__device__ __forceinline__ void norm_phase(const Args& args, const int wv, LAS unsigned char* lds, int l) {
     PHASE_LOCALS;
     const int li = l >> 1;
     const float* x = (l == 0 && MODE < 2) ? ARG_IN(I_X) : (const float*)ARG_OUT();
@@ -442,7 +521,7 @@
             }
 #pragma unroll
             for (int j = 0; j < 8; ++j) v[j] = v[j] * rstd * gv[j] + sh[j];
-            GAS v2u* o8 = (GAS v2u*)(Hb + (size_t)m * DM) + lane;
+            GAS v2u* o8 = (GAS v2u*)(Hb + (size_t)m * LDH) + lane;
 #pragma unroll
             for (int j = 0; j < 8; ++j) { v2u w; w.x = pk2(v[j].x, v[j].y); w.y = pk2(v[j].z, v[j].w); o8[64 * j] = w; }
             if (MODE == 0) {
@@ -463,7 +542,7 @@
     }
 }
 
-__device__ __forceinline__ void pooldiff_phase(const Args& args, int l) {
+__device__ __forceinline__ void pooldiff_phase(const Args& args, const int wv, int l) {
     PHASE_LOCALS;
     const float* x = (const float*)ARG_OUT();
     const float* gain = ARG_IN(I_GAIN) + (size_t)(l * 2) * DM;
@@ -488,11 +567,11 @@
             const float inv = 1.0f / (float)((tp + 1 < w) ? (tp + 1) : w);
             const f32x4 d0 = (s0 * inv - y0) * g0, d1 = (s1 * inv - y1) * g1;
             v4u o; o.x = pk2(d0.x, d0.y); o.y = pk2(d0.z, d0.w); o.z = pk2(d1.x, d1.y); o.w = pk2(d1.z, d1.w);
-            *(GAS v4u*)(Hb + m * DM + col) = o; }
-    }
-}
-
-__device__ __forceinline__ void convgate_phase(const Args& args, int l) {
+            *(GAS v4u*)(Hb + m * LDH + col) = o; }
+    }
+}
+
+__device__ __forceinline__ void convgate_phase(const Args& args, const int wv, int l) {
     PHASE_LOCALS;
     const float* cw = ARG_IN(I_CONVW) + (size_t)l * 3 * F2; const float* cb = ARG_IN(I_CONVB) + (size_t)l * F2;
     const int gw = bid * NWAVES + wave, NGW = G * NWAVES;
@@ -512,11 +591,11 @@
           ba[0] = a0.x; ba[1] = a0.y; ba[2] = a0.z; ba[3] = a0.w; ba[4] = a1.x; ba[5] = a1.y; ba[6] = a1.z; ba[7] = a1.w;
           bg[0] = b0.x; bg[1] = b0.y; bg[2] = b0.z; bg[3] = b0.w; bg[4] = b1.x; bg[5] = b1.y; bg[6] = b1.z; bg[7] = b1.w; }
         v4u pa2 = {0u, 0u, 0u, 0u}, pa1 = {0u, 0u, 0u, 0u}, pg2 = {0u, 0u, 0u, 0u}, pg1 = {0u, 0u, 0u, 0u};
-        if (tp0 >= 2) { const bf16* r2 = U + (size_t)(t0 - 2) * F2 + col; const bf16* r1 = U + (size_t)(t0 - 1) * F2 + col;
+        if (tp0 >= 2) { const bf16* r2 = U + (size_t)(t0 - 2) * LDU + col; const bf16* r1 = U + (size_t)(t0 - 1) * LDU + col;
             pa2 = *(const GAS v4u*)r2; pg2 = *(const GAS v4u*)(r2 + DFF); pa1 = *(const GAS v4u*)r1; pg1 = *(const GAS v4u*)(r1 + DFF); }
 #pragma unroll 4
         for (int i = 0; i < 16; ++i) {
-            const bf16* r0 = U + (size_t)(t0 + i) * F2 + col;
+            const bf16* r0 = U + (size_t)(t0 + i) * LDU + col;
             const v4u ca = *(const GAS v4u*)r0, cg = *(const GAS v4u*)(r0 + DFF);
             unsigned ow[4];
 #pragma unroll
@@ -527,7 +606,7 @@
                 const float yg1 = bg[2 * q + 1] + wgt[0][2 * q + 1] * bfhi(pg2[q]) + wgt[1][2 * q + 1] * bfhi(pg1[q]) + wgt[2][2 * q + 1] * bfhi(cg[q]);
                 ow[q] = pk2(silu_f(yg0) * ya0, silu_f(yg1) * ya1); }
             v4u o; o.x = ow[0]; o.y = ow[1]; o.z = ow[2]; o.w = ow[3];
-            *(GAS v4u*)(A + (size_t)(t0 + i) * DFF + col) = o;
+            *(GAS v4u*)(A + (size_t)(t0 + i) * LDACT + col) = o;
             pa2 = pa1; pa1 = ca; pg2 = pg1; pg1 = cg;
         }
     }
@@ -599,16 +678,16 @@
         *(LAS f32x4*)(Fs + 4 * tid) = (v + off) * LOG2E;
     }
     bf16x8 qr[8];
-    { const bf16* qp = Q + (rowbase + tpos) * DM + h * HD + hi * 8;
+    { const bf16* qp = Q + (rowbase + tpos) * LDH + h * HD + hi * 8;
 #pragma unroll
       for (int d0 = 0; d0 < 8; ++d0) qr[d0] = *(const GAS bf16x8*)(qp + d0 * 16); }
     const int sr = tid >> 4, sc = (tid & 15) * 8;
     const unsigned vst0 = v_st(sr, sc), vst1 = v_st(32 + sr, sc), kws = KSWZ(sr, sc * 2);
-    const bf16* Kh = K + rowbase * DM + h * HD + sc; const bf16* Vh = V + rowbase * DM + h * HD + sc;
+    const bf16* Kh = K + rowbase * LDH + h * HD + sc; const bf16* Vh = V + rowbase * LDH + h * HD + sc;
     const unsigned vrd = ldsb + OFF_V + v_rd_base(lane);
     bf16x8 st_k0, st_k1, st_v0, st_v1;
-#define SLOAD(k0) do { st_k0 = *(const GAS bf16x8*)(Kh + (size_t)((k0) + sr) * DM); st_k1 = *(const GAS bf16x8*)(Kh + (size_t)((k0) + 32 + sr) * DM); \
-                       st_v0 = *(const GAS bf16x8*)(Vh + (size_t)((k0) + sr) * DM); st_v1 = *(const GAS bf16x8*)(Vh + (size_t)((k0) + 32 + sr) * DM); } while (0)
+#define SLOAD(k0) do { st_k0 = *(const GAS bf16x8*)(Kh + (size_t)((k0) + sr) * LDH); st_k1 = *(const GAS bf16x8*)(Kh + (size_t)((k0) + 32 + sr) * LDH); \
+                       st_v0 = *(const GAS bf16x8*)(Vh + (size_t)((k0) + sr) * LDH); st_v1 = *(const GAS bf16x8*)(Vh + (size_t)((k0) + 32 + sr) * LDH); } while (0)
 #define SWRITE(bf) do { *(LAS bf16x8*)(lds + OFF_K + (bf) * SHM_K + kws) = st_k0; *(LAS bf16x8*)(lds + OFF_K + (bf) * SHM_K + kws + 32 * 256) = st_k1; \
                         *(LAS bf16x8*)(lds + OFF_V + (bf) * SHM_V + vst0) = st_v0; *(LAS bf16x8*)(lds + OFF_V + (bf) * SHM_V + vst1) = st_v1; } while (0)
     int jt = (P0 + QB - 1) / KVBLK;
@@ -702,18 +781,18 @@
     if (FOX) { if (hi == 0) li_l[r32] = l_reg; LDS_WAIT();
 #pragma unroll
         for (int r = 0; r < 16; ++r) rli[r] = __builtin_amdgcn_rcpf(li_l[crow(r, hi)]); }
-    bf16* Ow = O + (rowbase + qlo) * DM + h * HD;
+    bf16* Ow = O + (rowbase + qlo) * LDH + h * HD;
 #pragma unroll
     for (int r = 0; r < 16; ++r) { const int orow = crow(r, hi);
 #pragma unroll
         for (int d0 = 0; d0 < 4; ++d0) { const float v = FOX ? o[d0][r] * rli[r] : o[d0][r];
             const float vn = __shfl_xor(v, 1);
-            if ((r32 & 1) == 0) *(GAS unsigned*)(Ow + (size_t)orow * DM + d0 * 32 + r32) = cvtpk(v, vn); } }
+            if ((r32 & 1) == 0) *(GAS unsigned*)(Ow + (size_t)orow * LDH + d0 * 32 + r32) = cvtpk(v, vn); } }
 }
 #undef PK4
 }
 
-__device__ __forceinline__ void attention_phase(const Args& args, LAS unsigned char* lds, int li) {
+__device__ __forceinline__ void attention_phase(const Args& args, const int wv, LAS unsigned char* lds, int li) {
     PHASE_LOCALS;
     volatile LAS unsigned* MISC = (volatile LAS unsigned*)(lds + MISC_OFF);
     const bf16* Q = (const bf16*)(ws + WS_Q); const bf16* K = (const bf16*)(ws + WS_K); const bf16* V = (const bf16*)(ws + WS_V); bf16* O = (bf16*)(ws + WS_AO);
@@ -732,31 +811,58 @@
 }
 
 template <int KIND>
-__device__ __forceinline__ void gemm_bf16_phase(const Args& args, LAS unsigned char* lds, int l) {
+__device__ __forceinline__ void gemm_bf16_phase(const Args& args, const int wv, LAS unsigned char* lds, int l) {
     PHASE_LOCALS;
     const bf16* Hb = (const bf16*)(ws + WS_H);
     if (KIND == 0) {
-        pg8::Gemm g{Hb, (const bf16*)(ws + WS_WIN) + (size_t)(l >> 1) * NQKV * DM, M, NQKV, DM, DM, 0};
+        pg8::Gemm g{Hb, (const bf16*)(ws + WS_WIN + (l >> 1) * SZ_WIN), M, NQKV, DM, LDH, LDW, 0, 256, 128};
         pg8::StaticOrder S; S.init(M, NQKV, G, bid);
-        pg8::EpiBf16 E{(bf16*)(ws + WS_Q), DM, DM, (size_t)M * DM};
+        pg8::EpiBf16 E{(bf16*)(ws + WS_Q), LDH, DM, (size_t)(WS_K - WS_Q) / 2, PROBE_SKIP_EPI ? (&args.probe)[zz] : 0};
         pg8::gemm_phase<pg8::EpiBf16, pg8::StaticOrder, true, true>(lds, g, S, E, tid);
     } else {
-        pg8::Gemm g{Hb, (const bf16*)(ws + WS_WUP) + (size_t)l * F2 * DM, M, F2, DM, DM, 0};
+        pg8::Gemm g{Hb, (const bf16*)(ws + WS_WUP + l * SZ_WUP), M, F2, DM, LDH, LDW, 0, 128, DFF};
         pg8::StaticOrder S; S.init(M, F2, G, bid);
-        pg8::EpiBf16 E{(bf16*)(ws + WS_U), F2, 0, 0};
-        pg8::gemm_phase<pg8::EpiBf16, pg8::StaticOrder, true, true>(lds, g, S, E, tid);
-    }
-}
-__device__ __forceinline__ void gemm_resid_phase(const Args& args, LAS unsigned char* lds, int l, int kind) {
+        pg8::EpiConvGate E{(bf16*)(ws + WS_ACT), LDACT, ARG_IN(I_CONVW) + (size_t)l * 3 * F2, ARG_IN(I_CONVB) + (size_t)l * F2, (float*)(ws + WS_EDGE), (LAS float*)(lds + HALO_OFF), F2, DFF};
+        pg8::gemm_phase<pg8::EpiConvGate, pg8::StaticOrder, true, true>(lds, g, S, E, tid);
+    }
+}
+__device__ __forceinline__ void gemm_resid_phase(const Args& args, const int wv, LAS unsigned char* lds, int l, int kind) {
     PHASE_LOCALS;
     const int li = l >> 1;
     const float* modl = (const float*)(ws + WS_MOD) + (size_t)l * BATCH * NMOD;
     float* out = ARG_OUT();
-    pg8::Gemm g; pg8::EpiResid E{out, out, modl + (kind == 2 ? 5 * DM : 2 * DM), nullptr};
-    if (kind == 0) { g = pg8::Gemm{(const bf16*)(ws + WS_AO), (const bf16*)(ws + WS_WOUT) + (size_t)li * DM * DM, M, DM, DM, DM, 0}; if (l == 0) E.xin = ARG_IN(I_X); }
-    else if (kind == 1) { g = pg8::Gemm{(const bf16*)(ws + WS_H), (const bf16*)(ws + WS_WPOOL) + (size_t)li * 4 * 512 * 512, M, DM, 512, DM, 1}; E.pscale = ARG_IN(I_PSCALE) + (size_t)li * DM; }
-    else g = pg8::Gemm{(const bf16*)(ws + WS_ACT), (const bf16*)(ws + WS_WDOWN) + (size_t)l * DM * DFF, M, DM, DFF, DFF, 0};
+    pg8::Gemm g; pg8::EpiResid E{out, (&args.probe)[zz] ? (float*)(ws + WS_U) : out, modl + (kind == 2 ? 5 * DM : 2 * DM), nullptr};
+    if (kind == 0) { g = pg8::Gemm{(const bf16*)(ws + WS_AO), (const bf16*)(ws + WS_WOUT + li * SZ_WOUT), M, DM, DM, LDH, LDW, 0, 256, 128}; if (l == 0) E.xin = ARG_IN(I_X); }
+    else if (kind == 1) { g = pg8::Gemm{(const bf16*)(ws + WS_H), (const bf16*)(ws + WS_WPOOL + li * SZ_WPOOL), M, DM, 512, LDH, LDWP, 1, 256, 128}; E.pscale = ARG_IN(I_PSCALE) + (size_t)li * DM; }
+    else g = pg8::Gemm{(const bf16*)(ws + WS_ACT), (const bf16*)(ws + WS_WDOWN + l * SZ_WDOWN), M, DM, DFF, LDACT, LDWD, 0, 256, 128};
     pg8::StaticOrder S; S.init(M, DM, G, bid);
+    if (kind == 2) {
+        const float* cw = ARG_IN(I_CONVW) + (size_t)l * 3 * F2; const float* cb = ARG_IN(I_CONVB) + (size_t)l * F2;
+        const float* edge = (const float*)(ws + WS_EDGE); bf16* ACT = (bf16*)(ws + WS_ACT);
+        pg8::Unit u0;
+        for (int ui = 0; S.next(ui, u0); ++ui) {
+            if ((u0.pm & 7) == 0) continue;
+            const float* ep = edge + (size_t)(u0.pm - 1) * 8 * DFF;
+            for (int q = tid; q < DFF / 4; q += 512) { const int col = q * 4;
+                f32x4 ua[4], ug[4];
+                ua[0] = *(const GAS f32x4*)(ep + (2 * 2 + 0) * DFF + col); ug[0] = *(const GAS f32x4*)(ep + (2 * 2 + 1) * DFF + col);
+                ua[1] = *(const GAS f32x4*)(ep + (3 * 2 + 0) * DFF + col); ug[1] = *(const GAS f32x4*)(ep + (3 * 2 + 1) * DFF + col);
+                ua[2] = *(const GAS f32x4*)(ep + (4 * 2 + 0) * DFF + col); ug[2] = *(const GAS f32x4*)(ep + (4 * 2 + 1) * DFF + col);
+                ua[3] = *(const GAS f32x4*)(ep + (5 * 2 + 0) * DFF + col); ug[3] = *(const GAS f32x4*)(ep + (5 * 2 + 1) * DFF + col);
+                const f32x4 w0a = *(const GAS f32x4*)(cw + col), w1a = *(const GAS f32x4*)(cw + F2 + col), w2a = *(const GAS f32x4*)(cw + 2 * F2 + col), ba = *(const GAS f32x4*)(cb + col);
+                const f32x4 w0g = *(const GAS f32x4*)(cw + DFF + col), w1g = *(const GAS f32x4*)(cw + F2 + DFF + col), w2g = *(const GAS f32x4*)(cw + 2 * F2 + DFF + col), bg = *(const GAS f32x4*)(cb + DFF + col);
+#pragma unroll
+                for (int rr = 0; rr < 2; ++rr) {
+                    const f32x4 ya = ba + w0a * ua[rr] + w1a * ua[rr + 1] + w2a * ua[rr + 2], yg = bg + w0g * ug[rr] + w1g * ug[rr + 1] + w2g * ug[rr + 2];
+                    float o[4];
+#pragma unroll
+                    for (int e = 0; e < 4; ++e) o[e] = ya[e] * yg[e] * __builtin_amdgcn_rcpf(1.0f + __expf(-yg[e]));
+                    v2u w; w.x = pk2(o[0], o[1]); w.y = pk2(o[2], o[3]);
+                    *(GAS v2u*)(ACT + (size_t)(u0.pm * 256 + rr) * LDACT + col) = w; }
+            }
+        }
+        VM_WAIT(); __syncthreads();
+    }
     pg8::gemm_phase<pg8::EpiResid, pg8::StaticOrder, false, true>(lds, g, S, E, tid);
 }
 
@@ -771,6 +877,7 @@
     volatile LAS unsigned* MISC = (volatile LAS unsigned*)(lds + MISC_OFF);
     if (threadIdx.x < 32) MISC[threadIdx.x] = 0u;
     __syncthreads();
+    const int wv = __builtin_amdgcn_readfirstlane((int)threadIdx.x >> 6);
     if (MK_N_LAUNCHES == 1) (void)xcd_barrier_post((unsigned*)(args.ws + WS_CTL) + CW_BAR, MISC + 8);
 #define PH_LO() ((&args.ph_lo)[opaque_zero()])
 #define PH_HI() ((&args.ph_hi)[opaque_zero()])
@@ -778,31 +885,29 @@
 #define SEAM(k) do { if (IN(k) && IN((k) + 1)) { XcdBarrier bb_; bb_.bar = (unsigned*)((&args.ws)[opaque_zero()] + WS_CTL) + CW_BAR; bb_.x = xb_xcc_id(); \
         bb_.st = (volatile LAS unsigned*)(lds + MISC_OFF) + 8; xcd_barrier(bb_); } } while (0)
 
-    if (EN(0) && IN(0)) p0_prologue(args, lds);
+    if (EN(0) && IN(0)) p0_prologue(args, wv, lds);
     SEAM(0);
-    if (EN(1) && IN(1)) p0b_modreduce(args);
+    if (EN(1) && IN(1)) p0b_modreduce(args, wv);
     SEAM(1);
 
     for (int l = 0; l < DEPTH; ++l) {
         const int pb = 2 + l * 8; const bool attn = (l & 1) == 0;
-        if (EN(2) && IN(pb + 0)) { if (attn) norm_phase<0>(args, lds, l); else norm_phase<1>(args, lds, l); }
+        if (EN(2) && IN(pb + 0)) { if (attn) norm_phase<0>(args, wv, lds, l); else norm_phase<1>(args, wv, lds, l); }
         SEAM(pb + 0);
-        if (EN(3) && IN(pb + 1)) { if (attn) gemm_bf16_phase<0>(args, lds, l); else pooldiff_phase(args, l); }
+        if (EN(3) && IN(pb + 1)) { if (attn) gemm_bf16_phase<0>(args, wv, lds, l); else pooldiff_phase(args, wv, l); }
         SEAM(pb + 1);
-        if (EN(4) && IN(pb + 2)) { if (attn) attention_phase(args, lds, l >> 1); }
+        if (EN(4) && IN(pb + 2)) { if (attn) attention_phase(args, wv, lds, l >> 1); }
         if (attn) SEAM(pb + 2);
-        if (EN(5) && IN(pb + 3)) gemm_resid_phase(args, lds, l, attn ? 0 : 1);
+        if (EN(5) && IN(pb + 3)) gemm_resid_phase(args, wv, lds, l, attn ? 0 : 1);
         SEAM(pb + 3);
-        if (EN(6) && IN(pb + 4)) norm_phase<2>(args, lds, l);
+        if (EN(6) && IN(pb + 4)) norm_phase<2>(args, wv, lds, l);
         SEAM(pb + 4);
-        if (EN(7) && IN(pb + 5)) gemm_bf16_phase<1>(args, lds, l);
+        if (EN(7) && IN(pb + 5)) gemm_bf16_phase<1>(args, wv, lds, l);
         SEAM(pb + 5);
-        if (EN(8) && IN(pb + 6)) convgate_phase(args, l);
-        SEAM(pb + 6);
-        if (EN(9) && IN(pb + 7)) gemm_resid_phase(args, lds, l, 2);
+        if (EN(9) && IN(pb + 7)) gemm_resid_phase(args, wv, lds, l, 2);
         SEAM(pb + 7);
     }
-    if (EN(10) && IN(NPHASES - 1)) norm_phase<3>(args, lds, 0);
+    if (EN(10) && IN(NPHASES - 1)) norm_phase<3>(args, wv, lds, 0);
 #undef IN
 #undef SEAM
 }
@@ -827,6 +932,11 @@
     a.ph_lo = 0; a.ph_hi = NPHASES;
     hipLaunchKernelGGL(fwd_kernel, dim3(grid), dim3(NWAVES * 64), LDS_BYTES, stream, a);
 #else
-    for (int p = 0; p < NPHASES; ++p) { a.ph_lo = p; a.ph_hi = p + 1; hipLaunchKernelGGL(fwd_kernel, dim3(grid), dim3(NWAVES * 64), LDS_BYTES, stream, a); }
+    for (int p = 0; p < NPHASES; ++p) { a.ph_lo = p; a.ph_hi = p + 1; a.probe = 0;
+        const int kind = p < 2 ? p : (p == NPHASES - 1 ? 10 : 2 + (p - 2) % 8);
+        const bool dbl = (PROBE_MASK >> kind) & 1;
+        if (dbl) { a.probe = 1; hipLaunchKernelGGL(fwd_kernel, dim3(grid), dim3(NWAVES * 64), LDS_BYTES, stream, a); a.probe = 0;
+                   if (kind == 4) (void)hipMemsetAsync((char*)d_ws + WS_CTL + CW_QUEUE * 4, 0, 1024, stream); }
+        hipLaunchKernelGGL(fwd_kernel, dim3(grid), dim3(NWAVES * 64), LDS_BYTES, stream, a); }
 #endif
 }
```
